# Performance work log

Measured on AMD Instinct MI355X. Metric: run time of the kernel, lower is better.

The kernel has to match this reference:

```python
"""One inference step of a hybrid bidirectional diffusion / flow-matching backbone.

Four interleaved trunk layers; layer l uses token mixer (l mod 3):
  0: multi-head latent attention (low-rank compressed KV, decoupled rotary key, 2-D axial rotary on latents)
  1: bidirectional S5 diagonal complex state-space layer (groups of 16 channels -> 64-dim complex state), GLU
  2: bidirectional gated linear attention (low-rank data-dependent gate, chunked form)
Each mixer branch carries a SiLU gate path of the branch width (Mamba-style widening); no separate channel mixer.
Each sub-layer: RMSNorm -> adaLN shift/scale -> mixer -> RMSNorm -> adaLN gate -> residual add.
Context tokens are modulated by c_ctx and read only context; latent tokens are modulated by c and read
latent + cached context (attention: one softmax over both; scans: start from the final context state).

Inputs:
  x_prompt        (BATCH, SEQ, D_MODEL)        context tokens of new requests
  x_sample        (DEC_BATCH, DEC_SEQ, D_MODEL) noisy latent tokens (grid rows = DEC_SEQ // GRID_W)
  cache_mla_ckv   (DEC_BATCH, N_A, PAST_LEN, KV_LORA)  normalised compressed context KV latents
  cache_mla_krope (DEC_BATCH, N_A, PAST_LEN, QK_ROPE)  context rotary keys (no position applied)
  state_s5        (DEC_BATCH, N_B, 2, S5_GROUPS, S5_STATE, 2)  final context S5 states [dir, ..., re/im]
  state_gla       (DEC_BATCH, N_C, 2, GLA_HEADS, GLA_DK, GLA_DV) final context GLA states per direction
  c (DEC_BATCH, D_MODEL), c_ctx (D_MODEL,), then weights.
Returns the tuple:
  (y_prompt (BATCH, SEQ, D_MODEL),
   y_sample (DEC_BATCH, DEC_SEQ, D_MODEL),
   new_mla_ckv (BATCH, N_A, SEQ, KV_LORA),
   new_mla_krope (BATCH, N_A, SEQ, QK_ROPE),
   new_state_s5 (BATCH, N_B, 2, S5_GROUPS, S5_STATE, 2),
   new_state_gla (BATCH, N_C, 2, GLA_HEADS, GLA_DK, GLA_DV))
"""
import math
import jax
import jax.numpy as jnp
from jax import lax
import numpy as np

D_MODEL = 2048
BATCH = 16
SEQ = 256
DEPTH = 4
DEC_BATCH = 8
DEC_SEQ = 1024
PAST_LEN = 256

GRID_W = 64
N_MIXERS = 3
N_A = (DEPTH + 2) // 3
N_B = (DEPTH + 1) // 3
N_C = DEPTH // 3
NORM_EPS = 1e-6

MLA_HEADS = 16
QK_NOPE = 128
QK_ROPE = 64
V_HEAD = 128
KV_LORA = 512
MLA_WIDTH = MLA_HEADS * V_HEAD
MLA_NQ = MLA_HEADS * (QK_NOPE + QK_ROPE)
MLA_IN = MLA_NQ + KV_LORA + QK_ROPE + MLA_WIDTH
ROPE_BASE = 10000.0
Q_BLOCK = 128

S5_WIDTH = D_MODEL
S5_GROUP = 16
S5_GROUPS = S5_WIDTH // S5_GROUP
S5_STATE = 64
DT_MIN = 1e-3
DT_MAX = 1e-1

GLA_HEADS = 4
GLA_DK = D_MODEL // 2 // GLA_HEADS
GLA_DV = D_MODEL // GLA_HEADS
GATE_RANK = 16
GATE_NORM = 16.0
GLA_CHUNK = 64
GLA_NK = GLA_HEADS * GLA_DK
GLA_NV = GLA_HEADS * GLA_DV
GLA_IN = 2 * GLA_NK + 2 * GLA_NV + 2 * GATE_RANK


def rms_norm(x, g):
    xf = x.astype(jnp.float32)
    y = xf * lax.rsqrt(jnp.mean(xf * xf, axis=-1, keepdims=True) + NORM_EPS)
    return (y * g.astype(jnp.float32)).astype(x.dtype)


def ada_modulation(cond, w, b):
    m = jax.nn.silu(cond) @ w + b
    shift, scale, gate = jnp.split(m[:, None, :], 3, axis=-1)
    return shift, scale, gate


def axial_rope_angles(n_tok):
    rows = n_tok // GRID_W
    row = jnp.repeat(jnp.arange(rows), GRID_W).astype(jnp.float32)
    col = jnp.tile(jnp.arange(GRID_W), rows).astype(jnp.float32)
    half = QK_ROPE // 2
    inv_freq = 1.0 / (ROPE_BASE ** (jnp.arange(0, half, 2, dtype=jnp.float32) / half))
    return row[:, None] * inv_freq, col[:, None] * inv_freq


def rotate_half_pairs(x, ang):
    x1, x2 = jnp.split(x, 2, axis=-1)
    cos = jnp.cos(ang)[:, None, :].astype(x.dtype)
    sin = jnp.sin(ang)[:, None, :].astype(x.dtype)
    return jnp.concatenate([x1 * cos - x2 * sin, x1 * sin + x2 * cos], axis=-1)


def apply_axial_rope(x, ang_row, ang_col):
    xr, xc = jnp.split(x, 2, axis=-1)
    return jnp.concatenate([rotate_half_pairs(xr, ang_row), rotate_half_pairs(xc, ang_col)], axis=-1)


def blocked_attention(q, k, v):
    b, s, h, dq = q.shape
    nb = s // Q_BLOCK
    scale = dq ** -0.5
    qb = q.reshape(b, nb, Q_BLOCK, h, dq).transpose(1, 0, 2, 3, 4)

    def one_block(qi):
        sc = jnp.einsum('bqhd,bkhd->bhqk', qi, k).astype(jnp.float32) * scale
        p = jax.nn.softmax(sc, axis=-1).astype(v.dtype)
        return jnp.einsum('bhqk,bkhd->bqhd', p, v)

    o = lax.map(one_block, qb)
    return o.transpose(1, 0, 2, 3, 4).reshape(b, s, h, v.shape[-1])


def mla_project(h, w_in, kv_norm):
    b, t, _ = h.shape
    q, ckv, krope, gate = jnp.split(h @ w_in, [MLA_NQ, MLA_NQ + KV_LORA, MLA_NQ + KV_LORA + QK_ROPE], axis=-1)
    q = q.reshape(b, t, MLA_HEADS, QK_NOPE + QK_ROPE)
    return q, rms_norm(ckv, kv_norm), krope, gate


def mla_keys_values(ckv, krope, w_ukv):
    b, t, _ = ckv.shape
    kv = (ckv @ w_ukv).reshape(b, t, MLA_HEADS, QK_NOPE + V_HEAD)
    k_nope, v = jnp.split(kv, [QK_NOPE], axis=-1)
    k_rope = jnp.broadcast_to(krope[:, :, None, :], (b, t, MLA_HEADS, QK_ROPE))
    return jnp.concatenate([k_nope, k_rope], axis=-1), v


def mla_output(o, gate, w_out):
    b, t = o.shape[:2]
    return (o.reshape(b, t, MLA_WIDTH) * jax.nn.silu(gate)) @ w_out


def mla_context(h, w_in, kv_norm, w_ukv, w_out):
    q, ckv, krope, gate = mla_project(h, w_in, kv_norm)
    k, v = mla_keys_values(ckv, krope, w_ukv)
    return mla_output(blocked_attention(q, k, v), gate, w_out), ckv, krope


def mla_latent(h, ckv_ctx, krope_ctx, w_in, kv_norm, w_ukv, w_out):
    ang_r, ang_c = axial_rope_angles(h.shape[1])
    q, ckv, krope, gate = mla_project(h, w_in, kv_norm)
    q_nope, q_rope = jnp.split(q, [QK_NOPE], axis=-1)
    q = jnp.concatenate([q_nope, apply_axial_rope(q_rope, ang_r, ang_c)], axis=-1)
    krope = apply_axial_rope(krope[:, :, None, :], ang_r, ang_c)[:, :, 0]
    ckv_all = jnp.concatenate([ckv, ckv_ctx.astype(ckv.dtype)], axis=1)
    krope_all = jnp.concatenate([krope, krope_ctx.astype(krope.dtype)], axis=1)
    k, v = mla_keys_values(ckv_all, krope_all, w_ukv)
    return mla_output(blocked_attention(q, k, v), gate, w_out)


def s5_discretise(a_re, a_im, log_dt, b_re, b_im):
    a = lax.complex(a_re.astype(jnp.float32), a_im.astype(jnp.float32))
    dt = jnp.exp(log_dt.astype(jnp.float32))[:, None]
    a_bar = jnp.exp(a * dt)
    bmat = lax.complex(b_re.astype(jnp.float32), b_im.astype(jnp.float32))
    b_bar = ((a_bar - 1.0) / a)[..., None] * bmat
    return a_bar, b_bar


def s5_scan(u, a_bar, b_bar, cmat, h0, reverse):
    length = u.shape[1]
    edge = -1 if reverse else 0
    bu = jnp.einsum('gnp,blgp->blgn', b_bar, u)
    bu = bu.at[:, edge].add(a_bar * h0)
    a = jnp.broadcast_to(a_bar, (1, length) + a_bar.shape)

    def combine(e1, e2):
        a1, b1 = e1
        a2, b2 = e2
        return a2 * a1, a2 * b1 + b2

    _, states = lax.associative_scan(combine, (a, bu), reverse=reverse, axis=1)
    y = jnp.einsum('gpn,blgn->blgp', cmat, states).real
    return y, states[:, edge]


def s5_mixer(h, h0, w_in, a_re, a_im, log_dt, b_re, b_im, c_re, c_im, d, w_glu, b_glu, w_out):
    bsz, length, _ = h.shape
    u, gate = jnp.split(h @ w_in, 2, axis=-1)
    uf = u.astype(jnp.float32)
    ug = uf.reshape(bsz, length, S5_GROUPS, S5_GROUP)
    y = d.astype(jnp.float32) * uf
    finals = []
    for di in range(2):
        a_bar, b_bar = s5_discretise(a_re[di], a_im[di], log_dt[di], b_re[di], b_im[di])
        cmat = lax.complex(c_re[di].astype(jnp.float32), c_im[di].astype(jnp.float32))
        h_init = lax.complex(h0[:, di, ..., 0].astype(jnp.float32), h0[:, di, ..., 1].astype(jnp.float32))
        yd, hf = s5_scan(ug, a_bar, b_bar, cmat, h_init, reverse=(di == 1))
        y = y + yd.reshape(bsz, length, S5_WIDTH)
        finals.append(jnp.stack([hf.real, hf.imag], axis=-1))
    y = jax.nn.gelu(y).astype(h.dtype)
    y = y * jax.nn.sigmoid(y @ w_glu + b_glu)
    out = (y * jax.nn.silu(gate)) @ w_out
    return out, jnp.stack(finals, axis=1)


def gla_direction(q, k, v, g, s0):
    bsz, length, nh, dk = q.shape
    dv = v.shape[-1]
    nc = length // GLA_CHUNK

    def chunks(x):
        return x.reshape(bsz, nc, GLA_CHUNK, nh, x.shape[-1])

    qc, kc, vc, gc = chunks(q), chunks(k), chunks(v), chunks(g)
    bcum = jnp.cumsum(gc, axis=2)
    blast = bcum[:, :, -1:]
    q_t = qc * jnp.exp(bcum)
    k_t = kc * jnp.exp(-bcum)
    k_d = kc * jnp.exp(blast - bcum)
    mask = jnp.tril(jnp.ones((GLA_CHUNK, GLA_CHUNK), dtype=bool))
    att = jnp.where(mask, jnp.einsum('bnchk,bnshk->bnhcs', q_t, k_t), 0.0)
    o_intra = jnp.einsum('bnhcs,bnshv->bnchv', att, vc)

    def step(s, xs):
        qn, kn, vn, dn = xs
        o = jnp.einsum('bchk,bhkv->bchv', qn, s)
        s = dn[..., None] * s + jnp.einsum('bchk,bchv->bhkv', kn, vn)
        return s, o

    xs = (q_t.swapaxes(0, 1), k_d.swapaxes(0, 1), vc.swapaxes(0, 1), jnp.exp(blast[:, :, 0]).swapaxes(0, 1))
    s_fin, o_inter = lax.scan(step, s0, xs)
    o = o_intra + o_inter.swapaxes(0, 1)
    return o.reshape(bsz, length, nh, dv), s_fin


def gla_mixer(h, s0, w_in, w_g2, b_g, norm_g, w_out):
    bsz, length, _ = h.shape
    q, k, v, r, glr = jnp.split(h @ w_in, [GLA_NK, 2 * GLA_NK, 2 * GLA_NK + GLA_NV, 2 * GLA_NK + 2 * GLA_NV], axis=-1)
    q = q.astype(jnp.float32).reshape(bsz, length, GLA_HEADS, GLA_DK) * (GLA_DK ** -0.5)
    k = k.astype(jnp.float32).reshape(bsz, length, GLA_HEADS, GLA_DK)
    v = v.astype(jnp.float32).reshape(bsz, length, GLA_HEADS, GLA_DV)
    glr = glr.astype(jnp.float32).reshape(bsz, length, 2, GATE_RANK)
    o = jnp.zeros((bsz, length, GLA_HEADS, GLA_DV), jnp.float32)
    finals = []
    for di in range(2):
        g = jax.nn.log_sigmoid(glr[:, :, di] @ w_g2[di].astype(jnp.float32) + b_g[di].astype(jnp.float32)) / GATE_NORM
        g = g.reshape(bsz, length, GLA_HEADS, GLA_DK)
        rev = (lambda a: jnp.flip(a, axis=1)) if di == 1 else (lambda a: a)
        od, sf = gla_direction(rev(q), rev(k), rev(v), rev(g), s0[:, di].astype(jnp.float32))
        o = o + rev(od)
        finals.append(sf)
    o = rms_norm(o, norm_g).reshape(bsz, length, GLA_NV).astype(h.dtype)
    out = (o * jax.nn.silu(r)) @ w_out
    return out, jnp.stack(finals, axis=1)


def setup_inputs(seed: int = 0) -> dict:
    key = jax.random.key(seed)
    keys = iter(jax.random.split(key, 48))
    f32 = jnp.float32

    def nrm(shape, scale=1.0):
        return jax.random.normal(next(keys), shape, f32) * scale

    x_prompt = nrm((BATCH, SEQ, D_MODEL))
    x_sample = nrm((DEC_BATCH, DEC_SEQ, D_MODEL))
    cache_mla_ckv = nrm((DEC_BATCH, N_A, PAST_LEN, KV_LORA))
    cache_mla_krope = nrm((DEC_BATCH, N_A, PAST_LEN, QK_ROPE))
    state_s5 = nrm((DEC_BATCH, N_B, 2, S5_GROUPS, S5_STATE, 2), 0.5)
    state_gla = nrm((DEC_BATCH, N_C, 2, GLA_HEADS, GLA_DK, GLA_DV))
    c = nrm((DEC_BATCH, D_MODEL))
    c_ctx = nrm((D_MODEL,))
    ada_w = nrm((DEPTH, D_MODEL, 3 * D_MODEL), 0.5 * D_MODEL ** -0.5)
    ada_b = nrm((DEPTH, 3 * D_MODEL), 0.02)
    norm_pre = 1.0 + nrm((DEPTH, D_MODEL), 0.02)
    norm_post = 1.0 + nrm((DEPTH, D_MODEL), 0.02)
    mla_w_in = nrm((N_A, D_MODEL, MLA_IN), D_MODEL ** -0.5)
    mla_kv_norm = 1.0 + nrm((N_A, KV_LORA), 0.02)
    mla_w_ukv = nrm((N_A, KV_LORA, MLA_HEADS * (QK_NOPE + V_HEAD)), KV_LORA ** -0.5)
    mla_w_out = nrm((N_A, MLA_WIDTH, D_MODEL), MLA_WIDTH ** -0.5)
    s5_w_in = nrm((N_B, D_MODEL, 2 * S5_WIDTH), D_MODEL ** -0.5)
    s5_a_re = -0.5 + nrm((N_B, 2, S5_GROUPS, S5_STATE), 0.01)
    s5_a_im = np.pi * jnp.arange(S5_STATE, dtype=f32) + nrm((N_B, 2, S5_GROUPS, S5_STATE), 0.01)
    s5_log_dt = jax.random.uniform(next(keys), (N_B, 2, S5_GROUPS), f32, math.log(DT_MIN), math.log(DT_MAX))
    s5_b_re = nrm((N_B, 2, S5_GROUPS, S5_STATE, S5_GROUP), (2.0 * S5_GROUP) ** -0.5)
    s5_b_im = nrm((N_B, 2, S5_GROUPS, S5_STATE, S5_GROUP), (2.0 * S5_GROUP) ** -0.5)
    s5_c_re = nrm((N_B, 2, S5_GROUPS, S5_GROUP, S5_STATE), (2.0 * S5_STATE) ** -0.5)
    s5_c_im = nrm((N_B, 2, S5_GROUPS, S5_GROUP, S5_STATE), (2.0 * S5_STATE) ** -0.5)
    s5_d = nrm((N_B, S5_WIDTH), 0.5)
    s5_w_glu = nrm((N_B, S5_WIDTH, S5_WIDTH), S5_WIDTH ** -0.5)
    s5_b_glu = nrm((N_B, S5_WIDTH), 0.02)
    s5_w_out = nrm((N_B, S5_WIDTH, D_MODEL), S5_WIDTH ** -0.5)
    gla_w_in = nrm((N_C, D_MODEL, GLA_IN), D_MODEL ** -0.5)
    gla_w_g2 = nrm((N_C, 2, GATE_RANK, GLA_NK), GATE_RANK ** -0.5)
    gla_b_g = nrm((N_C, 2, GLA_NK), 0.02)
    gla_norm = 1.0 + nrm((N_C, GLA_DV), 0.02)
    gla_w_out = nrm((N_C, GLA_NV, D_MODEL), GLA_NV ** -0.5)
    return {
        'x_prompt': x_prompt, 'x_sample': x_sample,
        'cache_mla_ckv': cache_mla_ckv, 'cache_mla_krope': cache_mla_krope,
        'state_s5': state_s5, 'state_gla': state_gla,
        'c': c, 'c_ctx': c_ctx,
        'ada_w': ada_w, 'ada_b': ada_b, 'norm_pre': norm_pre, 'norm_post': norm_post,
        'mla_w_in': mla_w_in, 'mla_kv_norm': mla_kv_norm, 'mla_w_ukv': mla_w_ukv, 'mla_w_out': mla_w_out,
        's5_w_in': s5_w_in, 's5_a_re': s5_a_re, 's5_a_im': s5_a_im, 's5_log_dt': s5_log_dt,
        's5_b_re': s5_b_re, 's5_b_im': s5_b_im, 's5_c_re': s5_c_re, 's5_c_im': s5_c_im,
        's5_d': s5_d, 's5_w_glu': s5_w_glu, 's5_b_glu': s5_b_glu, 's5_w_out': s5_w_out,
        'gla_w_in': gla_w_in, 'gla_w_g2': gla_w_g2, 'gla_b_g': gla_b_g, 'gla_norm': gla_norm,
        'gla_w_out': gla_w_out,
    }


def reference(x_prompt, x_sample, cache_mla_ckv, cache_mla_krope, state_s5, state_gla, c, c_ctx,
              ada_w, ada_b, norm_pre, norm_post,
              mla_w_in, mla_kv_norm, mla_w_ukv, mla_w_out,
              s5_w_in, s5_a_re, s5_a_im, s5_log_dt, s5_b_re, s5_b_im, s5_c_re, s5_c_im,
              s5_d, s5_w_glu, s5_b_glu, s5_w_out,
              gla_w_in, gla_w_g2, gla_b_g, gla_norm, gla_w_out):
    ctx_batch = x_prompt.shape[0]
    xp, xs = x_prompt, x_sample
    ckv_out, krope_out, s5_out, gla_out = [], [], [], []
    for l in range(DEPTH):
        kind, j = l % N_MIXERS, l // N_MIXERS
        shift_p, scale_p, gate_p = ada_modulation(c_ctx[None, :], ada_w[l], ada_b[l])
        shift_s, scale_s, gate_s = ada_modulation(c, ada_w[l], ada_b[l])
        hp = rms_norm(xp, norm_pre[l]) * (1.0 + scale_p) + shift_p
        hs = rms_norm(xs, norm_pre[l]) * (1.0 + scale_s) + shift_s
        if kind == 0:
            wts = (mla_w_in[j], mla_kv_norm[j], mla_w_ukv[j], mla_w_out[j])
            op, ckv, krope = mla_context(hp, *wts)
            os_ = mla_latent(hs, cache_mla_ckv[:, j], cache_mla_krope[:, j], *wts)
            ckv_out.append(ckv)
            krope_out.append(krope)
        elif kind == 1:
            wts = (s5_w_in[j], s5_a_re[j], s5_a_im[j], s5_log_dt[j], s5_b_re[j], s5_b_im[j],
                   s5_c_re[j], s5_c_im[j], s5_d[j], s5_w_glu[j], s5_b_glu[j], s5_w_out[j])
            zero_state = jnp.zeros((ctx_batch, 2, S5_GROUPS, S5_STATE, 2), jnp.float32)
            op, st = s5_mixer(hp, zero_state, *wts)
            os_, _ = s5_mixer(hs, state_s5[:, j], *wts)
            s5_out.append(st)
        else:
            wts = (gla_w_in[j], gla_w_g2[j], gla_b_g[j], gla_norm[j], gla_w_out[j])
            zero_state = jnp.zeros((ctx_batch, 2, GLA_HEADS, GLA_DK, GLA_DV), jnp.float32)
            op, st = gla_mixer(hp, zero_state, *wts)
            os_, _ = gla_mixer(hs, state_gla[:, j], *wts)
            gla_out.append(st)
        xp = xp + gate_p * rms_norm(op, norm_post[l])
        xs = xs + gate_s * rms_norm(os_, norm_post[l])
    y_prompt = xp
    y_sample = xs
    new_mla_ckv = jnp.stack(ckv_out, axis=1)
    new_mla_krope = jnp.stack(krope_out, axis=1)
    new_state_s5 = jnp.stack(s5_out, axis=1)
    new_state_gla = jnp.stack(gla_out, axis=1)
    return (y_prompt, y_sample, new_mla_ckv, new_mla_krope, new_state_s5, new_state_gla)
```

## Files before the change

kernel.hip:

```cpp
#include <hip/hip_runtime.h>
#include <hip/hip_cooperative_groups.h>
#include <stdint.h>
#include <cstdio>
namespace cg = cooperative_groups;

#ifndef COOP
#define COOP 1
#endif

typedef unsigned short u16;
typedef short bf16x8 __attribute__((ext_vector_type(8)));
typedef short s16x4 __attribute__((ext_vector_type(4)));
typedef float f32x16 __attribute__((ext_vector_type(16)));
typedef float f32x4 __attribute__((ext_vector_type(4)));
typedef float f32x2 __attribute__((ext_vector_type(2)));
typedef unsigned u32x4 __attribute__((ext_vector_type(4)));
typedef unsigned u32x2 __attribute__((ext_vector_type(2)));
typedef __bf16 bfv2 __attribute__((ext_vector_type(2)));
#define DI __device__ __forceinline__
#define MFMA32(a, b, c) __builtin_amdgcn_mfma_f32_32x32x16_bf16((a), (b), (c), 0, 0, 0)

constexpr int D = 2048, NTOK = 12288, NCTX = 4096;
constexpr float EPS = 1e-6f;
constexpr size_t OUT_CKV = 25165824, OUT_KROPE = 29360128, OUT_S5 = 29884416, OUT_GLA = 30408704;
constexpr size_t WS_BAR = 0;
constexpr size_t WS_WT_MLA_IN = 16384;
constexpr size_t WS_WT_MLA_UKV = WS_WT_MLA_IN + 2ull * 5760 * 2048 * 2;
constexpr size_t WS_WT_MLA_OUT = WS_WT_MLA_UKV + 2ull * 4096 * 512 * 2;
constexpr size_t WS_WT_S5_IN = WS_WT_MLA_OUT + 2ull * 2048 * 2048 * 2;
constexpr size_t WS_WT_S5_GLU = WS_WT_S5_IN + 4096ull * 2048 * 2;
constexpr size_t WS_WT_S5_OUT = WS_WT_S5_GLU + 2048ull * 2048 * 2;
constexpr size_t WS_WT_GLA_IN = WS_WT_S5_OUT + 2048ull * 2048 * 2;
constexpr size_t WS_WT_GLA_OUT = WS_WT_GLA_IN + 6272ull * 2048 * 2;
constexpr size_t WS_MOD = WS_WT_GLA_OUT + 2048ull * 2048 * 2;
constexpr size_t WS_H = WS_MOD + 4ull * 9 * 6144 * 4;
constexpr size_t WS_OP = WS_H + 12288ull * 2048 * 2;
constexpr size_t WS_SCR = WS_OP + 12288ull * 2048 * 4;
constexpr size_t A_QB = WS_SCR;
constexpr size_t A_CKVRAW = A_QB + 12288ull * 3072 * 2;
constexpr size_t A_CKVALL = A_CKVRAW + 12288ull * 512 * 4;
constexpr size_t A_SGATE = A_CKVALL + 14336ull * 512 * 2;
constexpr size_t A_KB = A_SGATE + 12288ull * 2048 * 2;
constexpr size_t A_VT = A_KB + 14336ull * 16 * 192 * 2;
constexpr size_t B_U = WS_SCR;
constexpr size_t B_SGATE = B_U + 12288ull * 2048 * 4;
constexpr size_t B_YB = B_SGATE + 12288ull * 2048 * 2;
constexpr size_t B_Z = B_YB + 12288ull * 2048 * 4;
constexpr size_t C_QG = WS_SCR;
constexpr size_t C_KG = C_QG + 12288ull * 1024 * 2;
constexpr size_t C_VT = C_KG + 12288ull * 1024 * 2;
constexpr size_t C_SGATE = C_VT + 12288ull * 2048 * 2;
constexpr size_t C_GLR = C_SGATE + 12288ull * 2048 * 2;
constexpr size_t C_QT = C_GLR + 12288ull * 32 * 4;
constexpr size_t C_KT = C_QT + 2ull * 12288 * 1024 * 2;
constexpr size_t C_KDT = C_KT + 2ull * 12288 * 1024 * 2;
constexpr size_t C_DN = C_KDT + 2ull * 12288 * 1024 * 2;
constexpr size_t C_OB = C_DN + 2ull * 192 * 1024 * 4;

struct Params {
  const float *x_prompt, *x_sample, *cache_ckv, *cache_krope, *state_s5, *state_gla, *c, *c_ctx;
  const float *ada_w, *ada_b, *norm_pre, *norm_post;
  const float *mla_w_in, *mla_kv_norm, *mla_w_ukv, *mla_w_out;
  const float *s5_w_in, *s5_a_re, *s5_a_im, *s5_log_dt, *s5_b_re, *s5_b_im, *s5_c_re, *s5_c_im, *s5_d, *s5_w_glu, *s5_b_glu, *s5_w_out;
  const float *gla_w_in, *gla_w_g2, *gla_b_g, *gla_norm, *gla_w_out;
  float* out;
  char* ws;
};

DI unsigned pk2(float a, float b) { f32x2 v; v.x = a; v.y = b; bfv2 r = __builtin_convertvector(v, bfv2); return __builtin_bit_cast(unsigned, r); }
DI u16 f2bf(float a) { return (u16)(pk2(a, 0.f) & 0xffffu); }
DI float bf2f(u16 v) { return __uint_as_float(((unsigned)v) << 16); }
DI float bflo(unsigned v) { return __uint_as_float(v << 16); }
DI float bfhi(unsigned v) { return __uint_as_float(v & 0xffff0000u); }
DI float siluf(float x) { return x / (1.f + __expf(-x)); }
DI float sigmf(float x) { return 1.f / (1.f + __expf(-x)); }
DI f32x4 ld_bf4(const u16* p) { const u32x2 v = *(const u32x2*)p; f32x4 o = {bflo(v.x), bfhi(v.x), bflo(v.y), bfhi(v.y)}; return o; }
DI int crow(int reg, int h) { return (reg & 3) + 8 * (reg >> 2) + 4 * h; }
DI void st_bf4(u16* p, float a, float b, float c, float d) { u32x2 v; v.x = pk2(a, b); v.y = pk2(c, d); *(u32x2*)p = v; }
DI bf16x8 pack8(const f32x16& x, int s) {
  u32x4 p;
  p.x = pk2(x[8 * s + 0], x[8 * s + 1]); p.y = pk2(x[8 * s + 2], x[8 * s + 3]);
  p.z = pk2(x[8 * s + 4], x[8 * s + 5]); p.w = pk2(x[8 * s + 6], x[8 * s + 7]);
  return __builtin_bit_cast(bf16x8, p);
}
DI bf16x8 cat4(s16x4 lo, s16x4 hi) { return __builtin_shufflevector(lo, hi, 0, 1, 2, 3, 4, 5, 6, 7); }
DI float wave_sum(float v) {
#pragma unroll
  for (int o = 32; o >= 1; o >>= 1) v += __shfl_xor(v, o);
  return v;
}
DI int tid_() { int t = threadIdx.x; asm volatile("" : "+v"(t)); return t; }
DI int cond_of(int T) { return T < NCTX ? 8 : ((T - NCTX) >> 10); }
DI int kvrow_of(int T) { return T < NCTX ? T : NCTX + ((T - NCTX) >> 10) * 1280 + ((T - NCTX) & 1023); }

DI void ada_phase(const Params& p, float* smem) {
  const int tid = tid_();
  float* mod = (float*)(p.ws + WS_MOD);
  for (int it = blockIdx.x; it < 384; it += gridDim.x) {
    const int l = it / 96, n0 = (it % 96) * 64;
    __syncthreads();
    for (int i = tid; i < 9 * 2048; i += 256) { const int cd = i >> 11, k = i & 2047; const float v = cd < 8 ? p.c[cd * 2048 + k] : p.c_ctx[k]; smem[i] = siluf(v); }
    __syncthreads();
    const int c4 = tid & 15, ks = tid >> 4;
    const float* w = p.ada_w + (size_t)l * 2048 * 6144 + n0 + c4 * 4;
    float acc[9][4];
#pragma unroll
    for (int cd = 0; cd < 9; ++cd)
#pragma unroll
      for (int e = 0; e < 4; ++e) acc[cd][e] = 0.f;
#pragma unroll 4
    for (int kk = 0; kk < 128; ++kk) {
      const int k = ks * 128 + kk;
      const f32x4 wv = __builtin_nontemporal_load((const f32x4*)(w + (size_t)k * 6144));
#pragma unroll
      for (int cd = 0; cd < 9; ++cd) {
        const float s = smem[cd * 2048 + k];
#pragma unroll
        for (int e = 0; e < 4; ++e) acc[cd][e] += s * wv[e];
      }
    }
    __syncthreads();
#pragma unroll
    for (int cd = 0; cd < 9; ++cd)
#pragma unroll
      for (int e = 0; e < 4; ++e) smem[(ks * 9 + cd) * 64 + c4 * 4 + e] = acc[cd][e];
    __syncthreads();
    for (int o = tid; o < 576; o += 256) {
      const int cd = o >> 6, col = o & 63;
      float s = 0.f;
#pragma unroll
      for (int k2 = 0; k2 < 16; ++k2) s += smem[(k2 * 9 + cd) * 64 + col];
      mod[(size_t)(l * 9 + cd) * 6144 + n0 + col] = s + p.ada_b[l * 6144 + n0 + col];
    }
  }
  __syncthreads();
}

DI void transpose_job(const float* __restrict__ src, u16* __restrict__ dst, int K, int N, int Npad, float* tile) {
  const int tid = tid_();
  const int nkt = K / 64, total = nkt * (Npad / 64);
  for (int t = blockIdx.x; t < total; t += gridDim.x) {
    const int k0 = (t % nkt) * 64, n0 = (t / nkt) * 64;
    const int c = tid & 63, r0 = tid >> 6;
#pragma unroll
    for (int i = 0; i < 16; ++i) { const int r = r0 + 4 * i; tile[r * 65 + c] = (n0 + c < N) ? src[(size_t)(k0 + r) * N + n0 + c] : 0.f; }
    __syncthreads();
    const int n = tid >> 2, ks = (tid & 3) * 16;
    u32x4 v0, v1;
    v0.x = pk2(tile[(ks + 0) * 65 + n], tile[(ks + 1) * 65 + n]); v0.y = pk2(tile[(ks + 2) * 65 + n], tile[(ks + 3) * 65 + n]);
    v0.z = pk2(tile[(ks + 4) * 65 + n], tile[(ks + 5) * 65 + n]); v0.w = pk2(tile[(ks + 6) * 65 + n], tile[(ks + 7) * 65 + n]);
    v1.x = pk2(tile[(ks + 8) * 65 + n], tile[(ks + 9) * 65 + n]); v1.y = pk2(tile[(ks + 10) * 65 + n], tile[(ks + 11) * 65 + n]);
    v1.z = pk2(tile[(ks + 12) * 65 + n], tile[(ks + 13) * 65 + n]); v1.w = pk2(tile[(ks + 14) * 65 + n], tile[(ks + 15) * 65 + n]);
    u16* d = dst + (size_t)(n0 + n) * K + k0 + ks;
    *(u32x4*)d = v0; *(u32x4*)(d + 8) = v1;
    __syncthreads();
  }
}

DI void phase0(const Params& p, char* smem) {
  ada_phase(p, (float*)smem);
  float* tile = (float*)smem;
  char* ws = p.ws;
  for (int j = 0; j < 2; ++j) {
    transpose_job(p.mla_w_in + (size_t)j * 2048 * 5696, (u16*)(ws + WS_WT_MLA_IN) + (size_t)j * 5760 * 2048, 2048, 5696, 5760, tile);
    transpose_job(p.mla_w_ukv + (size_t)j * 512 * 4096, (u16*)(ws + WS_WT_MLA_UKV) + (size_t)j * 4096 * 512, 512, 4096, 4096, tile);
    transpose_job(p.mla_w_out + (size_t)j * 2048 * 2048, (u16*)(ws + WS_WT_MLA_OUT) + (size_t)j * 2048 * 2048, 2048, 2048, 2048, tile);
  }
  transpose_job(p.s5_w_in, (u16*)(ws + WS_WT_S5_IN), 2048, 4096, 4096, tile);
  transpose_job(p.s5_w_glu, (u16*)(ws + WS_WT_S5_GLU), 2048, 2048, 2048, tile);
  transpose_job(p.s5_w_out, (u16*)(ws + WS_WT_S5_OUT), 2048, 2048, 2048, tile);
  transpose_job(p.gla_w_in, (u16*)(ws + WS_WT_GLA_IN), 2048, 6176, 6272, tile);
  transpose_job(p.gla_w_out, (u16*)(ws + WS_WT_GLA_OUT), 2048, 2048, 2048, tile);
}

DI void norm_phase(const Params& p, int l, bool first) {
  const int lane = tid_() & 63, wv = tid_() >> 6;
  const float* mod = (const float*)(p.ws + WS_MOD);
  const u16* OP = (const u16*)(p.ws + WS_OP);
  u16* H = (u16*)(p.ws + WS_H);
  for (int T = blockIdx.x * 4 + wv; T < NTOK; T += gridDim.x * 4) {
    const int cd = cond_of(T);
    const float* xin = T < NCTX ? p.x_prompt + (size_t)T * D : p.x_sample + (size_t)(T - NCTX) * D;
    float* xrow = p.out + (size_t)T * D;
    f32x4 x[8];
    if (first) {
#pragma unroll
      for (int j = 0; j < 8; ++j) x[j] = *(const f32x4*)(xin + (j * 64 + lane) * 4);
    } else {
      const float* xold = (l == 1) ? xin : xrow;
      const u16* op = OP + (size_t)T * D;
      f32x4 o[8];
      float ss = 0.f;
#pragma unroll
      for (int j = 0; j < 8; ++j) { o[j] = ld_bf4(op + (j * 64 + lane) * 4); ss += o[j][0] * o[j][0] + o[j][1] * o[j][1] + o[j][2] * o[j][2] + o[j][3] * o[j][3]; }
      ss = wave_sum(ss);
      const float rstd = rsqrtf(ss * (1.f / D) + EPS);
      const float* npost = p.norm_post + (l - 1) * D;
      const float* gate = mod + (size_t)((l - 1) * 9 + cd) * 6144 + 4096;
#pragma unroll
      for (int j = 0; j < 8; ++j) {
        const int col = (j * 64 + lane) * 4;
        const f32x4 xo = *(const f32x4*)(xold + col), np = *(const f32x4*)(npost + col), g = *(const f32x4*)(gate + col);
        x[j] = xo + g * (o[j] * rstd * np);
        *(f32x4*)(xrow + col) = x[j];
      }
    }
    if (l < 4) {
      float ss = 0.f;
#pragma unroll
      for (int j = 0; j < 8; ++j) ss += x[j][0] * x[j][0] + x[j][1] * x[j][1] + x[j][2] * x[j][2] + x[j][3] * x[j][3];
      ss = wave_sum(ss);
      const float rstd = rsqrtf(ss * (1.f / D) + EPS);
      const float* npre = p.norm_pre + l * D;
      const float* sh = mod + (size_t)(l * 9 + cd) * 6144;
      u16* hrow = H + (size_t)T * D;
#pragma unroll
      for (int j = 0; j < 8; ++j) {
        const int col = (j * 64 + lane) * 4;
        const f32x4 np = *(const f32x4*)(npre + col), s1 = *(const f32x4*)(sh + col), sc = *(const f32x4*)(sh + 2048 + col);
        const f32x4 hv = x[j] * rstd * np * (1.f + sc) + s1;
        st_bf4(hrow + col, hv[0], hv[1], hv[2], hv[3]);
      }
    }
  }
}

template <bool SWAP, class Epi>
DI void gemm_tile(const int w, const u16* __restrict__ A, int lda, const u16* __restrict__ Bt, int ldb, int K, int m0, int n0, const Epi& epi, char* smem) {
  u16* As = (u16*)smem;
  u16* Bs = As + 256 * 72;
  const int tid = tid_(), lane = tid & 63, r = lane & 31, h = lane >> 5;
  const int wm = w >> 1, wn = w & 1;
  const int lrow = tid >> 3, lseg = tid & 7;
  const __amdgpu_buffer_rsrc_t Ars = __builtin_amdgcn_make_buffer_rsrc((void*)(A + (size_t)m0 * lda), 0, 0x7fffffff, 0x00020000);
  const __amdgpu_buffer_rsrc_t Brs = __builtin_amdgcn_make_buffer_rsrc((void*)(Bt + (size_t)n0 * ldb), 0, 0x7fffffff, 0x00020000);
  const int aoff = (lrow * lda + lseg * 8) * 2, boff = (lrow * ldb + lseg * 8) * 2;
  u32x4 ra[8], rb[4];
  f32x16 acc[4][2];
#pragma unroll
  for (int i = 0; i < 4; ++i)
#pragma unroll
    for (int j = 0; j < 2; ++j)
#pragma unroll
      for (int e = 0; e < 16; ++e) acc[i][j][e] = 0.f;
#define GT_GL(K0) { _Pragma("unroll") for (int q = 0; q < 8; ++q) ra[q] = __builtin_bit_cast(u32x4, __builtin_amdgcn_raw_buffer_load_b128(Ars, aoff, (32 * q * lda + (K0)) * 2, 0)); \
                    _Pragma("unroll") for (int q = 0; q < 4; ++q) rb[q] = __builtin_bit_cast(u32x4, __builtin_amdgcn_raw_buffer_load_b128(Brs, boff, (32 * q * ldb + (K0)) * 2, 0)); }
#define GT_LS() { _Pragma("unroll") for (int q = 0; q < 8; ++q) *(u32x4*)(As + (lrow + 32 * q) * 72 + lseg * 8) = ra[q]; \
                  _Pragma("unroll") for (int q = 0; q < 4; ++q) *(u32x4*)(Bs + (lrow + 32 * q) * 72 + lseg * 8) = rb[q]; }
  const int nk = K >> 6;
  GT_GL(0);
  __syncthreads();
  GT_LS();
  __syncthreads();
  const u16* as = As + (wm * 128 + r) * 72 + h * 8;
  const u16* bs = Bs + (wn * 64 + r) * 72 + h * 8;
  for (int kt = 0; kt < nk; ++kt) {
    { const int k1 = (kt + 1 < nk ? kt + 1 : kt) << 6; GT_GL(k1); }
    __builtin_amdgcn_sched_barrier(0);
#pragma unroll
    for (int ks = 0; ks < 4; ++ks) {
      bf16x8 b[2];
#pragma unroll
      for (int j = 0; j < 2; ++j) b[j] = *(const bf16x8*)(bs + j * 32 * 72 + ks * 16);
#pragma unroll
      for (int i = 0; i < 4; ++i) {
        const bf16x8 a = *(const bf16x8*)(as + i * 32 * 72 + ks * 16);
#pragma unroll
        for (int j = 0; j < 2; ++j) acc[i][j] = SWAP ? MFMA32(b[j], a, acc[i][j]) : MFMA32(a, b[j], acc[i][j]);
      }
    }
    __syncthreads();
    GT_LS();
    __syncthreads();
  }
#undef GT_GL
#undef GT_LS
  int lane2;
  asm volatile("v_mbcnt_lo_u32_b32 %0, -1, 0\n\tv_mbcnt_hi_u32_b32 %0, -1, %0" : "=v"(lane2));
  const int r2 = lane2 & 31, h2 = lane2 >> 5;
#pragma unroll
  for (int i = 0; i < 4; ++i)
#pragma unroll
    for (int j = 0; j < 2; ++j) epi(m0 + wm * 128 + i * 32, n0 + wn * 64 + j * 32, acc[i][j], r2, h2);
}

template <class F>
DI void for_tiles(int MT, int NT, const F& f) {
  const int G = gridDim.x;
  if ((G & 7) == 0 && (MT & 7) == 0) {
    const int G8 = G >> 3, xcd = blockIdx.x & 7, loc = blockIdx.x >> 3;
    const int SM = MT >> 3, SN = (NT + 7) >> 3, total = SM * SN * 64;
    for (int i = 0;; ++i) {
      const int u = (i * 8 + xcd) * G8 + loc;
      if (u >= total) break;
      const int sup = u >> 6, win = u & 63;
      const int mt = (sup % SM) * 8 + (win & 7), nt = (sup / SM) * 8 + (win >> 3);
      if (nt < NT) f(mt, nt);
    }
  } else {
    for (int t = blockIdx.x; t < MT * NT; t += G) f(t % MT, t / MT);
  }
}

DI void rope16(f32x16& v, int pos, int h) {
#pragma unroll
  for (int g = 0; g < 2; ++g)
#pragma unroll
    for (int e = 0; e < 4; ++e) {
      const int f = 8 * g + 4 * h + e;
      const float invf = exp2f(-(float)f * 0.83048202372184058696f);
      const float rev = ((float)pos * invf) * 0.15915494309189533577f;
      const float sn = __builtin_amdgcn_sinf(rev), cs = __builtin_amdgcn_cosf(rev);
      const float x1 = v[4 * g + e], x2 = v[4 * (g + 2) + e];
      v[4 * g + e] = x1 * cs - x2 * sn;
      v[4 * (g + 2) + e] = x1 * sn + x2 * cs;
    }
}

DI void mla_g1(const Params& p, int j, char* smem) {
  char* ws = p.ws;
  const u16* H = (const u16*)(ws + WS_H);
  const u16* Wt = (const u16*)(ws + WS_WT_MLA_IN) + (size_t)j * 5760 * 2048;
  auto epi = [&](int tm, int tn, const f32x16& acc, int r, int h) {
    char* ws2 = p.ws;
    u16* QB = (u16*)(ws2 + A_QB); float* CKVRAW = (float*)(ws2 + A_CKVRAW); u16* SG = (u16*)(ws2 + A_SGATE); u16* KB = (u16*)(ws2 + A_KB);
    float* okr = p.out + OUT_KROPE;
    const int m = tm + r;
    if (tn < 3072) {
      const int within = tn % 192;
      f32x16 v = acc;
      if (within >= 128 && m >= NCTX) { const int tl = (m - NCTX) & 1023; rope16(v, within < 160 ? (tl >> 6) : (tl & 63), h); }
#pragma unroll
      for (int g = 0; g < 4; ++g) st_bf4(QB + (size_t)m * 3072 + tn + 8 * g + 4 * h, v[4 * g], v[4 * g + 1], v[4 * g + 2], v[4 * g + 3]);
    } else if (tn < 3584) {
#pragma unroll
      for (int g = 0; g < 4; ++g) { f32x4 o = {acc[4 * g], acc[4 * g + 1], acc[4 * g + 2], acc[4 * g + 3]}; *(f32x4*)(CKVRAW + (size_t)m * 512 + (tn - 3072) + 8 * g + 4 * h) = o; }
    } else if (tn < 3648) {
      f32x16 v = acc;
      const int c0 = tn - 3584;
      if (m >= NCTX) { const int tl = (m - NCTX) & 1023; rope16(v, c0 == 0 ? (tl >> 6) : (tl & 63), h); }
      else {
        const int b = m >> 8, t = m & 255;
#pragma unroll
        for (int g = 0; g < 4; ++g) { f32x4 o = {v[4 * g], v[4 * g + 1], v[4 * g + 2], v[4 * g + 3]}; *(f32x4*)(okr + ((size_t)(b * 2 + j) * 256 + t) * 64 + c0 + 8 * g + 4 * h) = o; }
      }
      const size_t R = kvrow_of(m);
      for (int hd = 0; hd < 16; ++hd)
#pragma unroll
        for (int g = 0; g < 4; ++g) st_bf4(KB + (R * 16 + hd) * 192 + 128 + c0 + 8 * g + 4 * h, v[4 * g], v[4 * g + 1], v[4 * g + 2], v[4 * g + 3]);
    } else if (tn < 5696) {
#pragma unroll
      for (int g = 0; g < 4; ++g) st_bf4(SG + (size_t)m * 2048 + (tn - 3648) + 8 * g + 4 * h, siluf(acc[4 * g]), siluf(acc[4 * g + 1]), siluf(acc[4 * g + 2]), siluf(acc[4 * g + 3]));
    }
  };
  const int wv_ = __builtin_amdgcn_readfirstlane(tid_() >> 6);
  for_tiles(48, 45, [&](int mt, int nt) { gemm_tile<true>(wv_, H, 2048, Wt, 2048, 2048, mt * 256, nt * 128, epi, smem); });
}

DI void mla_a2(const Params& p, int j) {
  char* ws = p.ws;
  const int lane = tid_() & 63, wv = tid_() >> 6;
  const float* CKVRAW = (const float*)(ws + A_CKVRAW); u16* CKVALL = (u16*)(ws + A_CKVALL); u16* KB = (u16*)(ws + A_KB);
  const float* kvn = p.mla_kv_norm + j * 512;
  float* ockv = p.out + OUT_CKV;
  for (int R = blockIdx.x * 4 + wv; R < 14336; R += gridDim.x * 4) {
    int T = -1, cb = 0, ct = 0;
    if (R < NCTX) T = R;
    else { const int r2 = R - NCTX; cb = r2 / 1280; const int tp = r2 - cb * 1280; if (tp < 1024) T = NCTX + cb * 1024 + tp; else ct = tp - 1024; }
    u16* dst = CKVALL + (size_t)R * 512;
    if (T >= 0) {
      const float* src = CKVRAW + (size_t)T * 512;
      const f32x4 a = *(const f32x4*)(src + lane * 4), b = *(const f32x4*)(src + 256 + lane * 4);
      float ss = a[0] * a[0] + a[1] * a[1] + a[2] * a[2] + a[3] * a[3] + b[0] * b[0] + b[1] * b[1] + b[2] * b[2] + b[3] * b[3];
      ss = wave_sum(ss);
      const float rstd = rsqrtf(ss * (1.f / 512.f) + EPS);
      const f32x4 g0 = *(const f32x4*)(kvn + lane * 4), g1 = *(const f32x4*)(kvn + 256 + lane * 4);
      const f32x4 y0 = a * rstd * g0, y1 = b * rstd * g1;
      st_bf4(dst + lane * 4, y0[0], y0[1], y0[2], y0[3]);
      st_bf4(dst + 256 + lane * 4, y1[0], y1[1], y1[2], y1[3]);
      if (T < NCTX) {
        float* o = ockv + ((size_t)((T >> 8) * 2 + j) * 256 + (T & 255)) * 512;
        *(f32x4*)(o + lane * 4) = y0; *(f32x4*)(o + 256 + lane * 4) = y1;
      }
    } else {
      const float* src = p.cache_ckv + ((size_t)(cb * 2 + j) * 256 + ct) * 512;
      const f32x4 a = *(const f32x4*)(src + lane * 4), b = *(const f32x4*)(src + 256 + lane * 4);
      st_bf4(dst + lane * 4, a[0], a[1], a[2], a[3]);
      st_bf4(dst + 256 + lane * 4, b[0], b[1], b[2], b[3]);
      const float kr = p.cache_krope[((size_t)(cb * 2 + j) * 256 + ct) * 64 + lane];
      const u16 kb = f2bf(kr);
      for (int hd = 0; hd < 16; ++hd) KB[((size_t)R * 16 + hd) * 192 + 128 + lane] = kb;
    }
  }
}

DI void mla_g2(const Params& p, int j, char* smem) {
  char* ws = p.ws;
  const u16* CKVALL = (const u16*)(ws + A_CKVALL);
  const u16* Wt = (const u16*)(ws + WS_WT_MLA_UKV) + (size_t)j * 4096 * 512;
  u16* KB = (u16*)(ws + A_KB); u16* VT = (u16*)(ws + A_VT);
  auto epiK = [&](int tm, int tn, const f32x16& acc, int r, int h) {
    const size_t R = tm + r; const int hd = tn >> 8, wi = tn & 255;
#pragma unroll
    for (int g = 0; g < 4; ++g) st_bf4(KB + (R * 16 + hd) * 192 + wi + 8 * g + 4 * h, acc[4 * g], acc[4 * g + 1], acc[4 * g + 2], acc[4 * g + 3]);
  };
  auto epiV = [&](int tm, int tn, const f32x16& acc, int r, int h) {
    const int n = tn + r; const int hd = n >> 8, d = (n & 255) - 128;
    size_t base; int nkeys, key0;
    if (tm < NCTX) { base = (size_t)(tm >> 8) * 256 * 2048; nkeys = 256; key0 = tm & 255; }
    else { const int r2 = tm - NCTX; const int b = r2 / 1280; base = (size_t)NCTX * 2048 + (size_t)b * 1280 * 2048; nkeys = 1280; key0 = r2 - b * 1280; }
    u16* dst = VT + base + (size_t)(hd * 128 + d) * nkeys + key0;
#pragma unroll
    for (int g = 0; g < 4; ++g) st_bf4(dst + 8 * g + 4 * h, acc[4 * g], acc[4 * g + 1], acc[4 * g + 2], acc[4 * g + 3]);
  };
  const int wv_ = __builtin_amdgcn_readfirstlane(tid_() >> 6);
  for_tiles(56, 32, [&](int mt, int nt) {
    if ((nt & 1) == 0) gemm_tile<true>(wv_, CKVALL, 512, Wt, 512, 512, mt * 256, nt * 128, epiK, smem);
    else gemm_tile<false>(wv_, CKVALL, 512, Wt, 512, 512, mt * 256, nt * 128, epiV, smem);
  });
}

DI void mla_attn(const Params& p, char* smem) {
  char* ws = p.ws;
  const u16* QB = (const u16*)(ws + A_QB); const u16* KB = (const u16*)(ws + A_KB); const u16* VT = (const u16*)(ws + A_VT); const u16* SG = (const u16*)(ws + A_SGATE);
  u16* OG = (u16*)(ws + WS_H);
  char* Ks = smem;
  char* Vs = smem + 25600;
  const int tid = tid_();
  const int lane = tid & 63, w = tid >> 6, r = lane & 31, h = lane >> 5;
  const float SC = 0.07216878364870322f * 1.4426950408889634f;
  for (int it = blockIdx.x; it < 1536; it += gridDim.x) {
    int head, T0, R0, nkeys; size_t vbase;
    if (it < 1024) { const int b = it >> 7; head = (it >> 3) & 15; T0 = NCTX + b * 1024 + (it & 7) * 128; R0 = NCTX + b * 1280; nkeys = 1280; vbase = (size_t)NCTX * 2048 + (size_t)b * 1280 * 2048; }
    else { const int i2 = it - 1024; const int b = i2 >> 5; head = (i2 >> 1) & 15; T0 = b * 256 + (i2 & 1) * 128; R0 = b * 256; nkeys = 256; vbase = (size_t)b * 256 * 2048; }
    T0 += w * 32;
    bf16x8 qf[12];
    const u16* qp = QB + (size_t)(T0 + r) * 3072 + head * 192 + 8 * h;
#pragma unroll
    for (int ks = 0; ks < 12; ++ks) qf[ks] = *(const bf16x8*)(qp + ks * 16);
    f32x16 O[4];
#pragma unroll
    for (int dt = 0; dt < 4; ++dt)
#pragma unroll
      for (int e = 0; e < 16; ++e) O[dt][e] = 0.f;
    float mrun = -INFINITY, lrun = 0.f;
    const u16* kg = KB + ((size_t)R0 * 16 + head) * 192;
    const u16* vg = VT + vbase + (size_t)(head * 128) * nkeys;
    u32x4 rk[6], rv[4];
    const __amdgpu_buffer_rsrc_t Krs = __builtin_amdgcn_make_buffer_rsrc((void*)kg, 0, 0x7fffffff, 0x00020000);
    const __amdgpu_buffer_rsrc_t Vrs = __builtin_amdgcn_make_buffer_rsrc((void*)vg, 0, 0x7fffffff, 0x00020000);
    const int kvo = (tid >> 2) * 6144 + (tid & 3) * 16;
    const int vvo = (tid >> 3) * nkeys * 2 + (tid & 7) * 16;
#define AT_LOAD(KT0) { _Pragma("unroll") for (int i = 0; i < 6; ++i) rk[i] = __builtin_bit_cast(u32x4, __builtin_amdgcn_raw_buffer_load_b128(Krs, kvo + 64 * i, (KT0) * 6144, 0)); \
                       _Pragma("unroll") for (int i = 0; i < 4; ++i) rv[i] = __builtin_bit_cast(u32x4, __builtin_amdgcn_raw_buffer_load_b128(Vrs, vvo, (32 * i * nkeys + (KT0)) * 2, 0)); }
#define AT_STORE() { _Pragma("unroll") for (int i = 0; i < 6; ++i) *(u32x4*)(Ks + (tid >> 2) * 400 + ((tid & 3) + 4 * i) * 16) = rk[i]; \
                     _Pragma("unroll") for (int i = 0; i < 4; ++i) { const int sg = tid & 7; char* d = Vs + ((tid >> 3) + 32 * i) * 144 + (sg >> 1) * 32 + (sg & 1) * 8; \
                       u32x2 lo, hi; lo.x = rv[i].x; lo.y = rv[i].y; hi.x = rv[i].z; hi.y = rv[i].w; *(u32x2*)d = lo; *(u32x2*)(d + 16) = hi; } }
    AT_LOAD(0);
    __syncthreads();
    AT_STORE();
    __syncthreads();
    for (int kt0 = 0; kt0 < nkeys; kt0 += 64) {
      { const int kn = kt0 + 64 < nkeys ? kt0 + 64 : kt0; AT_LOAD(kn); }
#pragma unroll
      for (int sub = 0; sub < 2; ++sub) {
        f32x16 S;
#pragma unroll
        for (int e = 0; e < 16; ++e) S[e] = 0.f;
#pragma unroll
        for (int ks = 0; ks < 12; ++ks) { const bf16x8 kf = *(const bf16x8*)(Ks + (sub * 32 + r) * 400 + ks * 32 + h * 16); S = MFMA32(kf, qf[ks], S); }
        float mx = -INFINITY;
#pragma unroll
        for (int e = 0; e < 16; ++e) { S[e] *= SC; mx = fmaxf(mx, S[e]); }
        mx = fmaxf(mx, __shfl_xor(mx, 32));
        const float mnew = fmaxf(mrun, mx);
        const float alpha = __builtin_amdgcn_exp2f(mrun - mnew);
        mrun = mnew;
        float ps = 0.f;
#pragma unroll
        for (int e = 0; e < 16; ++e) { S[e] = __builtin_amdgcn_exp2f(S[e] - mnew); ps += S[e]; }
        lrun = lrun * alpha + ps;
#pragma unroll
        for (int dt = 0; dt < 4; ++dt)
#pragma unroll
          for (int e = 0; e < 16; ++e) O[dt][e] *= alpha;
#pragma unroll
        for (int s = 0; s < 2; ++s) {
          const bf16x8 pf = pack8(S, s);
#pragma unroll
          for (int dt = 0; dt < 4; ++dt) {
            const bf16x8 vf = *(const bf16x8*)(Vs + (dt * 32 + r) * 144 + (sub * 2 + s) * 32 + h * 16);
            O[dt] = MFMA32(vf, pf, O[dt]);
          }
        }
      }
      __syncthreads();
      AT_STORE();
      __syncthreads();
    }
#undef AT_LOAD
#undef AT_STORE
    lrun += __shfl_xor(lrun, 32);
    const float inv = 1.f / lrun;
#pragma unroll
    for (int dt = 0; dt < 4; ++dt)
#pragma unroll
      for (int g = 0; g < 4; ++g) {
        const size_t o = (size_t)(T0 + r) * 2048 + head * 128 + dt * 32 + 8 * g + 4 * h;
        const u32x2 sg = *(const u32x2*)(SG + o);
        st_bf4(OG + o, O[dt][4 * g] * inv * bflo(sg.x), O[dt][4 * g + 1] * inv * bfhi(sg.x), O[dt][4 * g + 2] * inv * bflo(sg.y), O[dt][4 * g + 3] * inv * bfhi(sg.y));
      }
  }
}

DI void gemm_out(const Params& p, const u16* A, const u16* Wt, char* smem) {
  u16* OP = (u16*)(p.ws + WS_OP);
  auto epi = [&](int tm, int tn, const f32x16& acc, int r, int h) {
    const size_t m = tm + r;
#pragma unroll
    for (int g = 0; g < 4; ++g) st_bf4(OP + m * 2048 + tn + 8 * g + 4 * h, acc[4 * g], acc[4 * g + 1], acc[4 * g + 2], acc[4 * g + 3]);
  };
  const int wv_ = __builtin_amdgcn_readfirstlane(tid_() >> 6);
  for_tiles(48, 16, [&](int mt, int nt) { gemm_tile<true>(wv_, A, 2048, Wt, 2048, 2048, mt * 256, nt * 128, epi, smem); });
}

DI void s5_g1(const Params& p, char* smem) {
  char* ws = p.ws;
  const u16* H = (const u16*)(ws + WS_H); const u16* Wt = (const u16*)(ws + WS_WT_S5_IN);
  u16* U = (u16*)(ws + B_U); u16* SG = (u16*)(ws + B_SGATE);
  auto epi = [&](int tm, int tn, const f32x16& acc, int r, int h) {
    const size_t m = tm + r;
    if (tn < 2048) {
#pragma unroll
      for (int g = 0; g < 4; ++g) st_bf4(U + m * 2048 + tn + 8 * g + 4 * h, acc[4 * g], acc[4 * g + 1], acc[4 * g + 2], acc[4 * g + 3]);
    } else {
#pragma unroll
      for (int g = 0; g < 4; ++g) st_bf4(SG + m * 2048 + (tn - 2048) + 8 * g + 4 * h, siluf(acc[4 * g]), siluf(acc[4 * g + 1]), siluf(acc[4 * g + 2]), siluf(acc[4 * g + 3]));
    }
  };
  const int wv_ = __builtin_amdgcn_readfirstlane(tid_() >> 6);
  for_tiles(48, 32, [&](int mt, int nt) { gemm_tile<true>(wv_, H, 2048, Wt, 2048, 2048, mt * 256, nt * 128, epi, smem); });
}

DI void s5_scan(const Params& p, char* smem) {
  char* ws = p.ws;
  const u16* U = (const u16*)(ws + B_U);
  u16* YF = (u16*)(ws + WS_OP); u16* YB = (u16*)(ws + B_YB);
  const int tid = tid_();
  const int lane = tid & 63;
  const int w = __builtin_amdgcn_readfirstlane(tid >> 6);
  char* Hs = smem + w * 12800;
  char* BUs = Hs + 4352;
  const int pcol = lane & 15, quad = lane >> 4;
  for (int it = blockIdx.x * 4 + w; it < 6144; it += gridDim.x * 4) {
    const int dir = it & 1; int rest = it >> 1;
    const bool lat = rest < 1024;
    int b, g, L, T0;
    if (lat) { b = rest >> 7; g = rest & 127; L = 1024; T0 = NCTX + b * 1024; }
    else { rest -= 1024; b = rest >> 7; g = rest & 127; L = 256; T0 = b * 256; }
    const int n = lane;
    const int pidx = (dir * 128 + g) * 64 + n;
    const float are = p.s5_a_re[pidx], aim = p.s5_a_im[pidx];
    const float dt = __expf(p.s5_log_dt[dir * 128 + g]);
    const float mag = __expf(are * dt), rev = (aim * dt) * 0.15915494309189533577f;
    const float abr = mag * __builtin_amdgcn_cosf(rev), abi = mag * __builtin_amdgcn_sinf(rev);
    const float nr = abr - 1.f, ni = abi, den = 1.f / (are * are + aim * aim);
    const float cr = (nr * are + ni * aim) * den, ci = (ni * are - nr * aim) * den;
    {
      const float* br = p.s5_b_re + (size_t)pidx * 16; const float* bi = p.s5_b_im + (size_t)pidx * 16;
      u32x4 re0, re1, im0, im1;
      {
        const f32x4 x0 = *(const f32x4*)(br), x1 = *(const f32x4*)(br + 4), x2 = *(const f32x4*)(br + 8), x3 = *(const f32x4*)(br + 12);
        const f32x4 y0 = *(const f32x4*)(bi), y1 = *(const f32x4*)(bi + 4), y2 = *(const f32x4*)(bi + 8), y3 = *(const f32x4*)(bi + 12);
        const f32x4 r0 = cr * x0 - ci * y0, r1 = cr * x1 - ci * y1, r2 = cr * x2 - ci * y2, r3 = cr * x3 - ci * y3;
        const f32x4 i0 = cr * y0 + ci * x0, i1 = cr * y1 + ci * x1, i2 = cr * y2 + ci * x2, i3 = cr * y3 + ci * x3;
        re0.x = pk2(r0[0], r0[1]); re0.y = pk2(r0[2], r0[3]); re0.z = pk2(r1[0], r1[1]); re0.w = pk2(r1[2], r1[3]);
        re1.x = pk2(r2[0], r2[1]); re1.y = pk2(r2[2], r2[3]); re1.z = pk2(r3[0], r3[1]); re1.w = pk2(r3[2], r3[3]);
        im0.x = pk2(i0[0], i0[1]); im0.y = pk2(i0[2], i0[3]); im0.z = pk2(i1[0], i1[1]); im0.w = pk2(i1[2], i1[3]);
        im1.x = pk2(i2[0], i2[1]); im1.y = pk2(i2[2], i2[3]); im1.z = pk2(i3[0], i3[1]); im1.w = pk2(i3[2], i3[3]);
      }
      char* d = BUs + n * 64;
      *(u32x4*)(d) = re0; *(u32x4*)(d + 16) = re1; *(u32x4*)(d + 32) = im0; *(u32x4*)(d + 48) = im1;
    }
    bf16x8 bfr[8];
#pragma unroll
    for (int nt = 0; nt < 8; ++nt) {
      u32x4 v = {0u, 0u, 0u, 0u};
      if (quad < 2) v = *(const u32x4*)(BUs + (16 * nt + pcol) * 32 + quad * 16);
      bfr[nt] = __builtin_bit_cast(bf16x8, v);
    }
    bf16x8 cf[4];
    {
      const float* c1 = p.s5_c_re + ((size_t)(dir * 128 + g) * 16 + pcol) * 64; const float* c2 = p.s5_c_im + ((size_t)(dir * 128 + g) * 16 + pcol) * 64;
#pragma unroll
      for (int s = 0; s < 4; ++s) {
        const f32x4 x = *(const f32x4*)(c1 + 16 * s + 4 * quad), y = *(const f32x4*)(c2 + 16 * s + 4 * quad);
        u32x4 pk; pk.x = pk2(x[0], -y[0]); pk.y = pk2(x[1], -y[1]); pk.z = pk2(x[2], -y[2]); pk.w = pk2(x[3], -y[3]);
        cf[s] = __builtin_bit_cast(bf16x8, pk);
      }
    }
    float hr = 0.f, hi = 0.f;
    if (lat) { const float* s0 = p.state_s5 + ((size_t)((b * 2 + dir) * 128 + g) * 64 + n) * 2; hr = s0[0]; hi = s0[1]; }
    u16* Y = dir ? YB : YF;
    const int t0 = dir ? L - 1 : 0, tstep = dir ? -1 : 1;
    const u16* ub = U + (size_t)T0 * 2048 + g * 16 + (quad & 1) * 8;
    u32x4 ua = {0u, 0u, 0u, 0u};
    if (quad < 2) ua = *(const u32x4*)(ub + (size_t)(t0 + tstep * pcol) * 2048);
    for (int s0_ = 0; s0_ < L; s0_ += 16) {
      const int tchunk = t0 + tstep * s0_;
      const bf16x8 af = __builtin_bit_cast(bf16x8, ua);
      if (s0_ + 16 < L && quad < 2) ua = *(const u32x4*)(ub + (size_t)(tchunk + tstep * (16 + pcol)) * 2048);
#pragma unroll
      for (int nt = 0; nt < 8; ++nt) {
        f32x4 z = {0.f, 0.f, 0.f, 0.f};
        z = __builtin_amdgcn_mfma_f32_16x16x32_bf16(af, bfr[nt], z, 0, 0, 0);
#pragma unroll
        for (int i = 0; i < 4; ++i) *(float*)(BUs + (4 * quad + i) * 528 + (16 * nt + pcol) * 4) = z[i];
      }
#pragma unroll 4
      for (int row = 0; row < 16; ++row) {
        const f32x2 bu = *(const f32x2*)(BUs + row * 528 + n * 8);
        const float nhr = abr * hr - abi * hi + bu.x, nhi = abr * hi + abi * hr + bu.y;
        hr = nhr; hi = nhi;
        if (!lat && s0_ == 0 && row == 0) { float* so = p.out + OUT_S5 + ((size_t)((b * 2 + dir) * 128 + g) * 64 + n) * 2; so[0] = hr; so[1] = hi; }
        *(unsigned*)(Hs + row * 272 + n * 4) = pk2(hr, hi);
      }
      f32x4 yacc = {0.f, 0.f, 0.f, 0.f};
#pragma unroll
      for (int s = 0; s < 4; ++s) {
        const bf16x8 hf = *(const bf16x8*)(Hs + pcol * 272 + s * 64 + quad * 16);
        yacc = __builtin_amdgcn_mfma_f32_16x16x32_bf16(hf, cf[s], yacc, 0, 0, 0);
      }
#pragma unroll
      for (int i = 0; i < 4; ++i) { const int tok = tchunk + tstep * (4 * quad + i); Y[(size_t)(T0 + tok) * 2048 + g * 16 + pcol] = f2bf(yacc[i]); }
    }
  }
}

DI float gelu_tanh(float x) {
  const float t = 0.7978845608028654f * (x + 0.044715f * x * x * x);
  const float e = __expf(2.f * t);
  const float th = 1.f - 2.f / (e + 1.f);
  return 0.5f * x * (1.f + th);
}

DI void s5_combine(const Params& p) {
  char* ws = p.ws;
  const u16* U = (const u16*)(ws + B_U); const u16* YF = (const u16*)(ws + WS_OP); const u16* YB = (const u16*)(ws + B_YB);
  u16* YG = (u16*)(ws + WS_H);
  const size_t n4 = (size_t)NTOK * 2048 / 4;
  for (size_t i = (size_t)blockIdx.x * 256 + tid_(); i < n4; i += (size_t)gridDim.x * 256) {
    const int col = (int)((i * 4) & 2047);
    const f32x4 u = ld_bf4(U + i * 4), a = ld_bf4(YF + i * 4), b = ld_bf4(YB + i * 4), d = *(const f32x4*)(p.s5_d + col);
    const f32x4 y = d * u + a + b;
    st_bf4(YG + i * 4, gelu_tanh(y[0]), gelu_tanh(y[1]), gelu_tanh(y[2]), gelu_tanh(y[3]));
  }
}

DI void s5_g2(const Params& p, char* smem) {
  char* ws = p.ws;
  const u16* YG = (const u16*)(ws + WS_H); const u16* Wt = (const u16*)(ws + WS_WT_S5_GLU); const u16* SG = (const u16*)(ws + B_SGATE);
  u16* Z = (u16*)(ws + B_Z);
  auto epi = [&](int tm, int tn, const f32x16& acc, int r, int h) {
    const size_t m = tm + r;
#pragma unroll
    for (int g = 0; g < 4; ++g) {
      const int n = tn + 8 * g + 4 * h;
      const f32x4 bg = *(const f32x4*)(p.s5_b_glu + n);
      const u32x2 yv = *(const u32x2*)(YG + m * 2048 + n), sg = *(const u32x2*)(SG + m * 2048 + n);
      st_bf4(Z + m * 2048 + n, bflo(yv.x) * sigmf(acc[4 * g] + bg[0]) * bflo(sg.x), bfhi(yv.x) * sigmf(acc[4 * g + 1] + bg[1]) * bfhi(sg.x),
             bflo(yv.y) * sigmf(acc[4 * g + 2] + bg[2]) * bflo(sg.y), bfhi(yv.y) * sigmf(acc[4 * g + 3] + bg[3]) * bfhi(sg.y));
    }
  };
  const int wv_ = __builtin_amdgcn_readfirstlane(tid_() >> 6);
  for_tiles(48, 16, [&](int mt, int nt) { gemm_tile<true>(wv_, YG, 2048, Wt, 2048, 2048, mt * 256, nt * 128, epi, smem); });
}

DI void gla_g1(const Params& p, char* smem) {
  char* ws = p.ws;
  const u16* H = (const u16*)(ws + WS_H); const u16* Wt = (const u16*)(ws + WS_WT_GLA_IN);
  u16* VT = (u16*)(ws + C_VT);
  auto epi = [&](int tm, int tn, const f32x16& acc, int r, int h) {
    char* ws2 = p.ws;
    u16* QG = (u16*)(ws2 + C_QG); u16* KG = (u16*)(ws2 + C_KG); u16* SG = (u16*)(ws2 + C_SGATE); float* GLR = (float*)(ws2 + C_GLR);
    const size_t m = tm + r;
    if (tn < 1024) {
#pragma unroll
      for (int g = 0; g < 4; ++g) st_bf4(QG + m * 1024 + tn + 8 * g + 4 * h, acc[4 * g] * 0.0625f, acc[4 * g + 1] * 0.0625f, acc[4 * g + 2] * 0.0625f, acc[4 * g + 3] * 0.0625f);
    } else if (tn < 2048) {
#pragma unroll
      for (int g = 0; g < 4; ++g) st_bf4(KG + m * 1024 + (tn - 1024) + 8 * g + 4 * h, acc[4 * g], acc[4 * g + 1], acc[4 * g + 2], acc[4 * g + 3]);
    } else if (tn >= 4096 && tn < 6144) {
#pragma unroll
      for (int g = 0; g < 4; ++g) st_bf4(SG + m * 2048 + (tn - 4096) + 8 * g + 4 * h, siluf(acc[4 * g]), siluf(acc[4 * g + 1]), siluf(acc[4 * g + 2]), siluf(acc[4 * g + 3]));
    } else if (tn == 6144) {
#pragma unroll
      for (int g = 0; g < 4; ++g) { f32x4 o = {acc[4 * g], acc[4 * g + 1], acc[4 * g + 2], acc[4 * g + 3]}; *(f32x4*)(GLR + m * 32 + 8 * g + 4 * h) = o; }
    }
  };
  auto epiV = [&](int tm, int tn, const f32x16& acc, int r, int h) {
    const int dv = tn - 2048 + r;
    u16* dst = VT + ((size_t)(tm >> 6) * 2048 + dv) * 64 + (tm & 63);
#pragma unroll
    for (int g = 0; g < 4; ++g) st_bf4(dst + 8 * g + 4 * h, acc[4 * g], acc[4 * g + 1], acc[4 * g + 2], acc[4 * g + 3]);
  };
  const int wv_ = __builtin_amdgcn_readfirstlane(tid_() >> 6);
  for_tiles(48, 49, [&](int mt, int nt) {
    if (nt >= 16 && nt < 32) gemm_tile<false>(wv_, H, 2048, Wt, 2048, 2048, mt * 256, nt * 128, epiV, smem);
    else gemm_tile<true>(wv_, H, 2048, Wt, 2048, 2048, mt * 256, nt * 128, epi, smem);
  });
}

DI float logsigf(float z) { return fminf(z, 0.f) - __logf(1.f + __expf(-fabsf(z))); }

DI void gla_gate(const Params& p, float* smem) {
  char* ws = p.ws;
  const u16* QG = (const u16*)(ws + C_QG); const u16* KG = (const u16*)(ws + C_KG); const float* GLR = (const float*)(ws + C_GLR);
  u16* QT = (u16*)(ws + C_QT); u16* KT = (u16*)(ws + C_KT); u16* KDT = (u16*)(ws + C_KDT); float* DN = (float*)(ws + C_DN);
  const int tid = tid_();
  for (int it = blockIdx.x; it < 1536; it += gridDim.x) {
    const int dir = it & 1, hd = (it >> 1) & 3, c = it >> 3;
    const int ch = hd * 256 + tid;
    __syncthreads();
    for (int i = tid; i < 1024; i += 256) smem[i] = GLR[(size_t)(c * 64 + (i >> 4)) * 32 + dir * 16 + (i & 15)];
    __syncthreads();
    float wg[16];
#pragma unroll
    for (int q = 0; q < 16; ++q) wg[q] = p.gla_w_g2[(size_t)(dir * 16 + q) * 1024 + ch];
    const float bg = p.gla_b_g[dir * 1024 + ch];
    float tot = 0.f;
    for (int i = 0; i < 64; ++i) {
      float z = bg;
#pragma unroll
      for (int q = 0; q < 16; ++q) z += smem[i * 16 + q] * wg[q];
      tot += logsigf(z) * 0.0625f;
    }
    DN[(size_t)(dir * 192 + c) * 1024 + ch] = __expf(tot);
    float run = 0.f;
    u16* kdrow = KDT + ((size_t)((dir * 192 + c) * 4 + hd) * 256 + tid) * 64;
    for (int i8 = 0; i8 < 8; ++i8) {
      float kdv[8];
#pragma unroll
      for (int e = 0; e < 8; ++e) {
        const int ii = i8 * 8 + e;
        const int i = dir ? 63 - ii : ii;
        float z = bg;
#pragma unroll
        for (int q = 0; q < 16; ++q) z += smem[i * 16 + q] * wg[q];
        run += logsigf(z) * 0.0625f;
        const size_t T = (size_t)c * 64 + i;
        const float q_ = bf2f(QG[T * 1024 + ch]), k_ = bf2f(KG[T * 1024 + ch]);
        QT[((size_t)dir * NTOK + T) * 1024 + ch] = f2bf(q_ * __expf(run));
        KT[((size_t)dir * NTOK + T) * 1024 + ch] = f2bf(k_ * __expf(-run));
        kdv[e] = k_ * __expf(tot - run);
      }
      u32x4 pk;
      if (dir) { pk.x = pk2(kdv[7], kdv[6]); pk.y = pk2(kdv[5], kdv[4]); pk.z = pk2(kdv[3], kdv[2]); pk.w = pk2(kdv[1], kdv[0]); }
      else { pk.x = pk2(kdv[0], kdv[1]); pk.y = pk2(kdv[2], kdv[3]); pk.z = pk2(kdv[4], kdv[5]); pk.w = pk2(kdv[6], kdv[7]); }
      const int tb = dir ? 56 - i8 * 8 : i8 * 8;
      *(u32x4*)(kdrow + tb) = pk;
    }
  }
  __syncthreads();
}

DI void gla_main(const Params& p, char* smem) {
  char* ws = p.ws;
  const u16* QT = (const u16*)(ws + C_QT); const u16* KT = (const u16*)(ws + C_KT); const u16* KDT = (const u16*)(ws + C_KDT); const u16* VT = (const u16*)(ws + C_VT);
  const float* DN = (const float*)(ws + C_DN);
  u16* OF = (u16*)(ws + WS_OP); u16* OB = (u16*)(ws + C_OB);
  u16* att = (u16*)smem;
  const int lane = tid_() & 63, w = tid_() >> 6, r = lane & 31, h = lane >> 5;
  for (int it = blockIdx.x; it < 768; it += gridDim.x) {
    const bool lat = it < 256;
    const int i2 = lat ? it : it - 256;
    const int bs = i2 >> 5, hd = (i2 >> 3) & 3, dir = (i2 >> 2) & 1, sl = i2 & 3;
    const int nc = lat ? 16 : 4, T0 = lat ? NCTX + bs * 1024 : bs * 256;
    const int vcol0 = hd * 512 + sl * 128 + w * 32;
    f32x16 S[8];
    if (lat) {
      const float* s0 = p.state_gla + ((size_t)((bs * 2 + dir) * 4 + hd) * 256) * 512 + (sl * 128 + w * 32 + r);
#pragma unroll
      for (int mt = 0; mt < 8; ++mt)
#pragma unroll
        for (int e = 0; e < 16; ++e) S[mt][e] = s0[(size_t)(32 * mt + crow(e, h)) * 512];
    } else {
#pragma unroll
      for (int mt = 0; mt < 8; ++mt)
#pragma unroll
        for (int e = 0; e < 16; ++e) S[mt][e] = 0.f;
    }
    u16* OD = dir ? OB : OF;
    for (int cc = 0; cc < nc; ++cc) {
      const int c = dir ? nc - 1 - cc : cc;
      const int Tc = T0 + c * 64, cgx = Tc >> 6;
      const u16* qt = QT + ((size_t)dir * NTOK + Tc) * 1024 + hd * 256;
      const u16* kt = KT + ((size_t)dir * NTOK + Tc) * 1024 + hd * 256;
      const u16* kdT = KDT + ((size_t)((dir * 192 + cgx) * 4 + hd) * 256) * 64;
      const u16* vT = VT + ((size_t)cgx * 2048 + vcol0 + r) * 64;
      const float* dn = DN + (size_t)(dir * 192 + cgx) * 1024 + hd * 256;
      {
        f32x16 a;
#pragma unroll
        for (int e = 0; e < 16; ++e) a[e] = 0.f;
        const int ci = w >> 1, si = w & 1;
        const u16* qa = qt + (size_t)(32 * ci + r) * 1024 + 8 * h; const u16* kb = kt + (size_t)(32 * si + r) * 1024 + 8 * h;
#pragma unroll
        for (int ks = 0; ks < 16; ++ks) a = MFMA32(*(const bf16x8*)(qa + ks * 16), *(const bf16x8*)(kb + ks * 16), a);
#pragma unroll
        for (int e = 0; e < 16; ++e) {
          const int cr_ = 32 * ci + crow(e, h), sc_ = 32 * si + r;
          const bool keep = dir ? (sc_ >= cr_) : (sc_ <= cr_);
          att[cr_ * 72 + sc_] = keep ? f2bf(a[e]) : (u16)0;
        }
      }
      __syncthreads();
      f32x16 o[2];
#pragma unroll
      for (int q = 0; q < 2; ++q)
#pragma unroll
        for (int e = 0; e < 16; ++e) o[q][e] = 0.f;
#pragma unroll
      for (int mt = 0; mt < 8; ++mt)
#pragma unroll
        for (int s = 0; s < 2; ++s) {
          const bf16x8 sf = pack8(S[mt], s);
#pragma unroll
          for (int q = 0; q < 2; ++q) {
            const u16* qa = qt + (size_t)(32 * q + r) * 1024 + 32 * mt + 16 * s + 4 * h;
            const s16x4 lo = *(const s16x4*)qa, hi = *(const s16x4*)(qa + 8);
            o[q] = MFMA32(cat4(lo, hi), sf, o[q]);
          }
        }
      bf16x8 vf[4];
#pragma unroll
      for (int ks = 0; ks < 4; ++ks) vf[ks] = *(const bf16x8*)(vT + ks * 16 + 8 * h);
#pragma unroll
      for (int q = 0; q < 2; ++q)
#pragma unroll
        for (int ks = 0; ks < 4; ++ks) { const bf16x8 af = *(const bf16x8*)(att + (32 * q + r) * 72 + ks * 16 + 8 * h); o[q] = MFMA32(af, vf[ks], o[q]); }
#pragma unroll
      for (int q = 0; q < 2; ++q)
#pragma unroll
        for (int e = 0; e < 16; ++e) OD[(size_t)(Tc + 32 * q + crow(e, h)) * 2048 + vcol0 + r] = f2bf(o[q][e]);
#pragma unroll
      for (int mt = 0; mt < 8; ++mt) {
#pragma unroll
        for (int g = 0; g < 4; ++g) {
          const f32x4 d4 = *(const f32x4*)(dn + 32 * mt + 8 * g + 4 * h);
#pragma unroll
          for (int e = 0; e < 4; ++e) S[mt][4 * g + e] *= d4[e];
        }
#pragma unroll
        for (int ks = 0; ks < 4; ++ks) { const bf16x8 af = *(const bf16x8*)(kdT + (size_t)(32 * mt + r) * 64 + ks * 16 + 8 * h); S[mt] = MFMA32(af, vf[ks], S[mt]); }
      }
      __syncthreads();
    }
    if (!lat) {
      float* so = p.out + OUT_GLA + ((size_t)((bs * 2 + dir) * 4 + hd) * 256) * 512 + (sl * 128 + w * 32 + r);
#pragma unroll
      for (int mt = 0; mt < 8; ++mt)
#pragma unroll
        for (int e = 0; e < 16; ++e) so[(size_t)(32 * mt + crow(e, h)) * 512] = S[mt][e];
    }
  }
}

DI void gla_norm(const Params& p) {
  char* ws = p.ws;
  const u16* OF = (const u16*)(ws + WS_OP); const u16* OB = (const u16*)(ws + C_OB); const u16* SG = (const u16*)(ws + C_SGATE);
  u16* OG = (u16*)(ws + WS_H);
  const int lane = tid_() & 63, wv = tid_() >> 6;
  for (int T = blockIdx.x * 4 + wv; T < NTOK; T += gridDim.x * 4) {
    f32x4 x[8];
    float ss[4] = {0.f, 0.f, 0.f, 0.f};
#pragma unroll
    for (int j = 0; j < 8; ++j) {
      const size_t o = (size_t)T * 2048 + (j * 64 + lane) * 4;
      x[j] = ld_bf4(OF + o) + ld_bf4(OB + o);
      ss[j >> 1] += x[j][0] * x[j][0] + x[j][1] * x[j][1] + x[j][2] * x[j][2] + x[j][3] * x[j][3];
    }
#pragma unroll
    for (int q = 0; q < 4; ++q) ss[q] = rsqrtf(wave_sum(ss[q]) * (1.f / 512.f) + EPS);
#pragma unroll
    for (int j = 0; j < 8; ++j) {
      const int col = (j * 64 + lane) * 4;
      const size_t o = (size_t)T * 2048 + col;
      const f32x4 ng = *(const f32x4*)(p.gla_norm + (col & 511));
      const u32x2 sg = *(const u32x2*)(SG + o);
      const f32x4 y = x[j] * ss[j >> 1] * ng;
      st_bf4(OG + o, y[0] * bflo(sg.x), y[1] * bfhi(sg.x), y[2] * bflo(sg.y), y[3] * bfhi(sg.y));
    }
  }
}

#define XB_TMO      128
#define XB_XCNT(j)  (256  + 64 * (j))
#define XB_XSUB(j)  (1280 + 64 * (j))
#define XB_XGEN(j)  (2304 + 64 * (j))
#define XB_TOP      3328
#define XB_TOPGEN   3392
#define XCD_BAR_WORDS 3456
#define XB_SPIN_CAP (1u << 18)
#define LAS __attribute__((address_space(3)))
DI unsigned xb_ld(unsigned* p) { return __hip_atomic_load(p, __ATOMIC_RELAXED, __HIP_MEMORY_SCOPE_AGENT); }
DI unsigned xb_add(unsigned* p, unsigned v) { return __hip_atomic_fetch_add(p, v, __ATOMIC_RELAXED, __HIP_MEMORY_SCOPE_AGENT); }
DI unsigned xb_xcc_id() { return (unsigned)__builtin_amdgcn_s_getreg((3 << 11) | 20) & 0xFu; }
#define XB_SPIN(cond, bar) do { unsigned _sp = 0; while (cond) { __builtin_amdgcn_s_sleep(1); \
    if ((++_sp & 255u) == 0u) { if (xb_ld(&(bar)[XB_TMO])) break; if (_sp > XB_SPIN_CAP) { atomicAdd(&(bar)[XB_TMO], 1u); break; } } } } while (0)
struct XcdBarrier { unsigned* bar; unsigned x; volatile LAS unsigned* st; };
DI XcdBarrier xcd_barrier_post(unsigned* bar, volatile LAS unsigned* st) {
  XcdBarrier b; b.bar = bar; b.x = xb_xcc_id(); b.st = st;
  if (threadIdx.x == 0) (void)xb_add(&bar[XB_XCNT(b.x)], 1u);
  return b;
}
DI void xcd_barrier_complete(unsigned* bar, unsigned x, unsigned& nloc, unsigned& nx) {
  const unsigned G = gridDim.x * gridDim.y * gridDim.z;
  unsigned sum, cnt, mine, sp = 0u;
  for (;;) {
    sum = 0u; cnt = 0u; mine = 0u;
#pragma unroll
    for (unsigned j = 0; j < 16; ++j) { const unsigned c = xb_ld(&bar[XB_XCNT(j)]); sum += c; cnt += (c > 0u) ? 1u : 0u; mine = (j == x) ? c : mine; }
    if (sum == G) break;
    __builtin_amdgcn_s_sleep(1);
    if ((++sp & 255u) == 0u) { if (xb_ld(&bar[XB_TMO])) break; if (sp > XB_SPIN_CAP) { atomicAdd(&bar[XB_TMO], 1u); break; } }
  }
  nloc = mine > 0u ? mine : 1u; nx = cnt > 0u ? cnt : 1u;
}
DI void xcd_barrier(const XcdBarrier& b) {
  asm volatile("s_waitcnt vmcnt(0)" ::: "memory");
  __syncthreads();
  if (threadIdx.x == 0) {
    unsigned* bar = b.bar;
    __builtin_amdgcn_s_waitcnt(0);
    unsigned nloc = b.st[0], nx = b.st[1];
    if (nloc == 0u) { xcd_barrier_complete(bar, b.x, nloc, nx); b.st[0] = nloc; b.st[1] = nx; }
    const unsigned old = xb_add(&bar[XB_XSUB(b.x)], 1u);
    const unsigned gen = old / nloc;
    if (old + 1u == (gen + 1u) * nloc) {
      __builtin_amdgcn_fence(__ATOMIC_RELEASE, "agent");
      asm volatile("s_waitcnt vmcnt(0)" ::: "memory");
      const unsigned og = xb_add(&bar[XB_TOP], 1u);
      const unsigned tg = og / nx;
      if (og + 1u == (tg + 1u) * nx) xb_add(&bar[XB_TOPGEN], 1u);
      else XB_SPIN(xb_ld(&bar[XB_TOPGEN]) == tg, bar);
      __builtin_amdgcn_fence(__ATOMIC_ACQUIRE, "agent");
      xb_add(&bar[XB_XGEN(b.x)], 1u);
      asm volatile("s_waitcnt vmcnt(0)" ::: "memory");
    } else {
      XB_SPIN(xb_ld(&bar[XB_XGEN(b.x)]) == gen, bar);
      __builtin_amdgcn_fence(__ATOMIC_ACQUIRE, "agent");
      asm volatile("s_waitcnt vmcnt(0)" ::: "memory");
    }
  }
  __syncthreads();
}

constexpr int NPHASE = 26;
#ifndef DUPMASK
#define DUPMASK 0u
#endif
template <int PH>
DI void run_phase(const Params& p, char* smem) {
  char* ws = p.ws;
  if constexpr (PH == 0) phase0(p, smem);
  else if constexpr (PH == 1) norm_phase(p, 0, true);
  else if constexpr (PH == 2) mla_g1(p, 0, smem);
  else if constexpr (PH == 3) mla_a2(p, 0);
  else if constexpr (PH == 4) mla_g2(p, 0, smem);
  else if constexpr (PH == 5) mla_attn(p, smem);
  else if constexpr (PH == 6) gemm_out(p, (const u16*)(ws + WS_H), (const u16*)(ws + WS_WT_MLA_OUT), smem);
  else if constexpr (PH == 7) norm_phase(p, 1, false);
  else if constexpr (PH == 8) s5_g1(p, smem);
  else if constexpr (PH == 9) s5_scan(p, smem);
  else if constexpr (PH == 10) s5_combine(p);
  else if constexpr (PH == 11) s5_g2(p, smem);
  else if constexpr (PH == 12) gemm_out(p, (const u16*)(ws + B_Z), (const u16*)(ws + WS_WT_S5_OUT), smem);
  else if constexpr (PH == 13) norm_phase(p, 2, false);
  else if constexpr (PH == 14) gla_g1(p, smem);
  else if constexpr (PH == 15) gla_gate(p, (float*)smem);
  else if constexpr (PH == 16) gla_main(p, smem);
  else if constexpr (PH == 17) gla_norm(p);
  else if constexpr (PH == 18) gemm_out(p, (const u16*)(ws + WS_H), (const u16*)(ws + WS_WT_GLA_OUT), smem);
  else if constexpr (PH == 19) norm_phase(p, 3, false);
  else if constexpr (PH == 20) mla_g1(p, 1, smem);
  else if constexpr (PH == 21) mla_a2(p, 1);
  else if constexpr (PH == 22) mla_g2(p, 1, smem);
  else if constexpr (PH == 23) mla_attn(p, smem);
  else if constexpr (PH == 24) gemm_out(p, (const u16*)(ws + WS_H), (const u16*)(ws + WS_WT_MLA_OUT) + (size_t)2048 * 2048, smem);
  else if constexpr (PH == 25) norm_phase(p, 4, false);
}

template <int PH>
DI void run_from(const Params& p, char* smem, const XcdBarrier& xb) {
  run_phase<PH>(p, smem);
  if constexpr ((DUPMASK >> PH) & 1u) { __syncthreads(); run_phase<PH>(p, smem); }
  if constexpr (PH + 1 < NPHASE) { xcd_barrier(xb); run_from<PH + 1>(p, smem, xb); }
}

#if COOP
__global__ void __launch_bounds__(256, 2) mega(Params p) {
  __shared__ __attribute__((aligned(16))) char smem[73728];
  __shared__ uint4 xb_words;
  cg::grid_group grid = cg::this_grid();
  if (p.out == nullptr) grid.sync();
  if (threadIdx.x == 0) xb_words = make_uint4(0u, 0u, 0u, 0u);
  __syncthreads();
  const XcdBarrier xb = xcd_barrier_post((unsigned*)(p.ws + WS_BAR), (volatile LAS unsigned*)&xb_words);
  run_from<0>(p, smem, xb);
}
#else
template <int PH>
__global__ void __launch_bounds__(256, 2) phase_k(Params p) {
  __shared__ __attribute__((aligned(16))) char smem[73728];
  run_phase<PH>(p, smem);
}
template <int PH>
static void launch_from(const Params& p, int grid, hipStream_t stream) {
  hipLaunchKernelGGL(phase_k<PH>, dim3(grid), dim3(256), 0, stream, p);
  if constexpr (PH + 1 < NPHASE) launch_from<PH + 1>(p, grid, stream);
}
#endif

extern "C" void kernel_launch(void* const* d_in, const int* in_sizes, int n_in, void* d_out, int out_size, void* d_ws, size_t ws_size, hipStream_t stream) {
  static int grid_blocks = 0;
  if (!grid_blocks) {
    int dev = 0, cus = 0, per_cu = 0;
    (void)hipGetDevice(&dev);
    (void)hipDeviceGetAttribute(&cus, hipDeviceAttributeMultiprocessorCount, dev);
#if COOP
    (void)hipOccupancyMaxActiveBlocksPerMultiprocessor(&per_cu, mega, 256, 0);
#else
    per_cu = 2;
#endif
    if (per_cu < 1) per_cu = 1;
    if (per_cu > 2) per_cu = 2;
    grid_blocks = cus * per_cu;
  }
  Params p{};
  const float** pp = (const float**)&p;
  for (int i = 0; i < 33; ++i) pp[i] = (const float*)d_in[i];
  p.out = (float*)d_out;
  p.ws = (char*)d_ws;
#if COOP
  (void)hipMemsetAsync(d_ws, 0, XCD_BAR_WORDS * 4, stream);
  void* args[] = {&p};
  hipError_t e = hipLaunchCooperativeKernel((void*)mega, dim3(grid_blocks), dim3(256), args, 0, stream);
  if (e != hipSuccess) fprintf(stderr, "cooperative launch failed: %s (grid %d)\n", hipGetErrorString(e), grid_blocks);
#else
  launch_from<0>(p, grid_blocks, stream);
#endif
}
```

Measured before the change: 4.666 ms.

## Pad workspace row strides to avoid channel conflicts and stage GLA Q/KD in LDS

Adds padded leading dimensions for the activation buffer H, the transposed weights, the compressed KV, the per-head keys and the GLA decayed Q/K buffers. The intent is to break power-of-two strides that cause memory channel or cache-set conflicts in the GEMM and attention loads. In gla_main, the per-chunk Q tile, the decay vector and the KD tile are now loaded into shared memory through buffer loads rather than read straight from global memory by each MFMA. This adds workspace footprint and extra barriers, and every producer and consumer of these buffers must agree on the new strides.

```diff
diff --git a/kernel.hip b/kernel.hip
--- a/kernel.hip
+++ b/kernel.hip
@@ -22,26 +22,27 @@
 
 constexpr int D = 2048, NTOK = 12288, NCTX = 4096;
 constexpr float EPS = 1e-6f;
+constexpr int LDH = 2112, LDW = 2112, LDC = 576, LDKB = 3136, LDQ = 1088;
 constexpr size_t OUT_CKV = 25165824, OUT_KROPE = 29360128, OUT_S5 = 29884416, OUT_GLA = 30408704;
 constexpr size_t WS_BAR = 0;
 constexpr size_t WS_WT_MLA_IN = 16384;
-constexpr size_t WS_WT_MLA_UKV = WS_WT_MLA_IN + 2ull * 5760 * 2048 * 2;
-constexpr size_t WS_WT_MLA_OUT = WS_WT_MLA_UKV + 2ull * 4096 * 512 * 2;
-constexpr size_t WS_WT_S5_IN = WS_WT_MLA_OUT + 2ull * 2048 * 2048 * 2;
-constexpr size_t WS_WT_S5_GLU = WS_WT_S5_IN + 4096ull * 2048 * 2;
-constexpr size_t WS_WT_S5_OUT = WS_WT_S5_GLU + 2048ull * 2048 * 2;
-constexpr size_t WS_WT_GLA_IN = WS_WT_S5_OUT + 2048ull * 2048 * 2;
-constexpr size_t WS_WT_GLA_OUT = WS_WT_GLA_IN + 6272ull * 2048 * 2;
-constexpr size_t WS_MOD = WS_WT_GLA_OUT + 2048ull * 2048 * 2;
+constexpr size_t WS_WT_MLA_UKV = WS_WT_MLA_IN + 2ull * 5760 * LDW * 2;
+constexpr size_t WS_WT_MLA_OUT = WS_WT_MLA_UKV + 2ull * 4096 * LDC * 2;
+constexpr size_t WS_WT_S5_IN = WS_WT_MLA_OUT + 2ull * 2048 * LDW * 2;
+constexpr size_t WS_WT_S5_GLU = WS_WT_S5_IN + 4096ull * LDW * 2;
+constexpr size_t WS_WT_S5_OUT = WS_WT_S5_GLU + 2048ull * LDW * 2;
+constexpr size_t WS_WT_GLA_IN = WS_WT_S5_OUT + 2048ull * LDW * 2;
+constexpr size_t WS_WT_GLA_OUT = WS_WT_GLA_IN + 6272ull * LDW * 2;
+constexpr size_t WS_MOD = WS_WT_GLA_OUT + 2048ull * LDW * 2;
 constexpr size_t WS_H = WS_MOD + 4ull * 9 * 6144 * 4;
-constexpr size_t WS_OP = WS_H + 12288ull * 2048 * 2;
+constexpr size_t WS_OP = WS_H + 12288ull * LDH * 2;
 constexpr size_t WS_SCR = WS_OP + 12288ull * 2048 * 4;
 constexpr size_t A_QB = WS_SCR;
 constexpr size_t A_CKVRAW = A_QB + 12288ull * 3072 * 2;
 constexpr size_t A_CKVALL = A_CKVRAW + 12288ull * 512 * 4;
-constexpr size_t A_SGATE = A_CKVALL + 14336ull * 512 * 2;
+constexpr size_t A_SGATE = A_CKVALL + 14336ull * LDC * 2;
 constexpr size_t A_KB = A_SGATE + 12288ull * 2048 * 2;
-constexpr size_t A_VT = A_KB + 14336ull * 16 * 192 * 2;
+constexpr size_t A_VT = A_KB + 14336ull * LDKB * 2;
 constexpr size_t B_U = WS_SCR;
 constexpr size_t B_SGATE = B_U + 12288ull * 2048 * 4;
 constexpr size_t B_YB = B_SGATE + 12288ull * 2048 * 2;
@@ -52,8 +53,8 @@
 constexpr size_t C_SGATE = C_VT + 12288ull * 2048 * 2;
 constexpr size_t C_GLR = C_SGATE + 12288ull * 2048 * 2;
 constexpr size_t C_QT = C_GLR + 12288ull * 32 * 4;
-constexpr size_t C_KT = C_QT + 2ull * 12288 * 1024 * 2;
-constexpr size_t C_KDT = C_KT + 2ull * 12288 * 1024 * 2;
+constexpr size_t C_KT = C_QT + 2ull * 12288 * LDQ * 2;
+constexpr size_t C_KDT = C_KT + 2ull * 12288 * LDQ * 2;
 constexpr size_t C_DN = C_KDT + 2ull * 12288 * 1024 * 2;
 constexpr size_t C_OB = C_DN + 2ull * 192 * 1024 * 4;
 
@@ -136,7 +137,7 @@
   __syncthreads();
 }
 
-DI void transpose_job(const float* __restrict__ src, u16* __restrict__ dst, int K, int N, int Npad, float* tile) {
+DI void transpose_job(const float* __restrict__ src, u16* __restrict__ dst, int K, int N, int Npad, int ldw, float* tile) {
   const int tid = tid_();
   const int nkt = K / 64, total = nkt * (Npad / 64);
   for (int t = blockIdx.x; t < total; t += gridDim.x) {
@@ -151,7 +152,7 @@
     v0.z = pk2(tile[(ks + 4) * 65 + n], tile[(ks + 5) * 65 + n]); v0.w = pk2(tile[(ks + 6) * 65 + n], tile[(ks + 7) * 65 + n]);
     v1.x = pk2(tile[(ks + 8) * 65 + n], tile[(ks + 9) * 65 + n]); v1.y = pk2(tile[(ks + 10) * 65 + n], tile[(ks + 11) * 65 + n]);
     v1.z = pk2(tile[(ks + 12) * 65 + n], tile[(ks + 13) * 65 + n]); v1.w = pk2(tile[(ks + 14) * 65 + n], tile[(ks + 15) * 65 + n]);
-    u16* d = dst + (size_t)(n0 + n) * K + k0 + ks;
+    u16* d = dst + (size_t)(n0 + n) * ldw + k0 + ks;
     *(u32x4*)d = v0; *(u32x4*)(d + 8) = v1;
     __syncthreads();
   }
@@ -162,15 +163,15 @@
   float* tile = (float*)smem;
   char* ws = p.ws;
   for (int j = 0; j < 2; ++j) {
-    transpose_job(p.mla_w_in + (size_t)j * 2048 * 5696, (u16*)(ws + WS_WT_MLA_IN) + (size_t)j * 5760 * 2048, 2048, 5696, 5760, tile);
-    transpose_job(p.mla_w_ukv + (size_t)j * 512 * 4096, (u16*)(ws + WS_WT_MLA_UKV) + (size_t)j * 4096 * 512, 512, 4096, 4096, tile);
-    transpose_job(p.mla_w_out + (size_t)j * 2048 * 2048, (u16*)(ws + WS_WT_MLA_OUT) + (size_t)j * 2048 * 2048, 2048, 2048, 2048, tile);
-  }
-  transpose_job(p.s5_w_in, (u16*)(ws + WS_WT_S5_IN), 2048, 4096, 4096, tile);
-  transpose_job(p.s5_w_glu, (u16*)(ws + WS_WT_S5_GLU), 2048, 2048, 2048, tile);
-  transpose_job(p.s5_w_out, (u16*)(ws + WS_WT_S5_OUT), 2048, 2048, 2048, tile);
-  transpose_job(p.gla_w_in, (u16*)(ws + WS_WT_GLA_IN), 2048, 6176, 6272, tile);
-  transpose_job(p.gla_w_out, (u16*)(ws + WS_WT_GLA_OUT), 2048, 2048, 2048, tile);
+    transpose_job(p.mla_w_in + (size_t)j * 2048 * 5696, (u16*)(ws + WS_WT_MLA_IN) + (size_t)j * 5760 * LDW, 2048, 5696, 5760, LDW, tile);
+    transpose_job(p.mla_w_ukv + (size_t)j * 512 * 4096, (u16*)(ws + WS_WT_MLA_UKV) + (size_t)j * 4096 * LDC, 512, 4096, 4096, LDC, tile);
+    transpose_job(p.mla_w_out + (size_t)j * 2048 * 2048, (u16*)(ws + WS_WT_MLA_OUT) + (size_t)j * 2048 * LDW, 2048, 2048, 2048, LDW, tile);
+  }
+  transpose_job(p.s5_w_in, (u16*)(ws + WS_WT_S5_IN), 2048, 4096, 4096, LDW, tile);
+  transpose_job(p.s5_w_glu, (u16*)(ws + WS_WT_S5_GLU), 2048, 2048, 2048, LDW, tile);
+  transpose_job(p.s5_w_out, (u16*)(ws + WS_WT_S5_OUT), 2048, 2048, 2048, LDW, tile);
+  transpose_job(p.gla_w_in, (u16*)(ws + WS_WT_GLA_IN), 2048, 6176, 6272, LDW, tile);
+  transpose_job(p.gla_w_out, (u16*)(ws + WS_WT_GLA_OUT), 2048, 2048, 2048, LDW, tile);
 }
 
 DI void norm_phase(const Params& p, int l, bool first) {
@@ -213,7 +214,7 @@
       const float rstd = rsqrtf(ss * (1.f / D) + EPS);
       const float* npre = p.norm_pre + l * D;
       const float* sh = mod + (size_t)(l * 9 + cd) * 6144;
-      u16* hrow = H + (size_t)T * D;
+      u16* hrow = H + (size_t)T * LDH;
 #pragma unroll
       for (int j = 0; j < 8; ++j) {
         const int col = (j * 64 + lane) * 4;
@@ -320,7 +321,7 @@
 DI void mla_g1(const Params& p, int j, char* smem) {
   char* ws = p.ws;
   const u16* H = (const u16*)(ws + WS_H);
-  const u16* Wt = (const u16*)(ws + WS_WT_MLA_IN) + (size_t)j * 5760 * 2048;
+  const u16* Wt = (const u16*)(ws + WS_WT_MLA_IN) + (size_t)j * 5760 * LDW;
   auto epi = [&](int tm, int tn, const f32x16& acc, int r, int h) {
     char* ws2 = p.ws;
     u16* QB = (u16*)(ws2 + A_QB); float* CKVRAW = (float*)(ws2 + A_CKVRAW); u16* SG = (u16*)(ws2 + A_SGATE); u16* KB = (u16*)(ws2 + A_KB);
@@ -347,14 +348,14 @@
       const size_t R = kvrow_of(m);
       for (int hd = 0; hd < 16; ++hd)
 #pragma unroll
-        for (int g = 0; g < 4; ++g) st_bf4(KB + (R * 16 + hd) * 192 + 128 + c0 + 8 * g + 4 * h, v[4 * g], v[4 * g + 1], v[4 * g + 2], v[4 * g + 3]);
+        for (int g = 0; g < 4; ++g) st_bf4(KB + R * LDKB + hd * 192 + 128 + c0 + 8 * g + 4 * h, v[4 * g], v[4 * g + 1], v[4 * g + 2], v[4 * g + 3]);
     } else if (tn < 5696) {
 #pragma unroll
       for (int g = 0; g < 4; ++g) st_bf4(SG + (size_t)m * 2048 + (tn - 3648) + 8 * g + 4 * h, siluf(acc[4 * g]), siluf(acc[4 * g + 1]), siluf(acc[4 * g + 2]), siluf(acc[4 * g + 3]));
     }
   };
   const int wv_ = __builtin_amdgcn_readfirstlane(tid_() >> 6);
-  for_tiles(48, 45, [&](int mt, int nt) { gemm_tile<true>(wv_, H, 2048, Wt, 2048, 2048, mt * 256, nt * 128, epi, smem); });
+  for_tiles(48, 45, [&](int mt, int nt) { gemm_tile<true>(wv_, H, LDH, Wt, LDW, 2048, mt * 256, nt * 128, epi, smem); });
 }
 
 DI void mla_a2(const Params& p, int j) {
@@ -367,7 +368,7 @@
     int T = -1, cb = 0, ct = 0;
     if (R < NCTX) T = R;
     else { const int r2 = R - NCTX; cb = r2 / 1280; const int tp = r2 - cb * 1280; if (tp < 1024) T = NCTX + cb * 1024 + tp; else ct = tp - 1024; }
-    u16* dst = CKVALL + (size_t)R * 512;
+    u16* dst = CKVALL + (size_t)R * LDC;
     if (T >= 0) {
       const float* src = CKVRAW + (size_t)T * 512;
       const f32x4 a = *(const f32x4*)(src + lane * 4), b = *(const f32x4*)(src + 256 + lane * 4);
@@ -389,7 +390,7 @@
       st_bf4(dst + 256 + lane * 4, b[0], b[1], b[2], b[3]);
       const float kr = p.cache_krope[((size_t)(cb * 2 + j) * 256 + ct) * 64 + lane];
       const u16 kb = f2bf(kr);
-      for (int hd = 0; hd < 16; ++hd) KB[((size_t)R * 16 + hd) * 192 + 128 + lane] = kb;
+      for (int hd = 0; hd < 16; ++hd) KB[(size_t)R * LDKB + hd * 192 + 128 + lane] = kb;
     }
   }
 }
@@ -397,12 +398,12 @@
 DI void mla_g2(const Params& p, int j, char* smem) {
   char* ws = p.ws;
   const u16* CKVALL = (const u16*)(ws + A_CKVALL);
-  const u16* Wt = (const u16*)(ws + WS_WT_MLA_UKV) + (size_t)j * 4096 * 512;
+  const u16* Wt = (const u16*)(ws + WS_WT_MLA_UKV) + (size_t)j * 4096 * LDC;
   u16* KB = (u16*)(ws + A_KB); u16* VT = (u16*)(ws + A_VT);
   auto epiK = [&](int tm, int tn, const f32x16& acc, int r, int h) {
     const size_t R = tm + r; const int hd = tn >> 8, wi = tn & 255;
 #pragma unroll
-    for (int g = 0; g < 4; ++g) st_bf4(KB + (R * 16 + hd) * 192 + wi + 8 * g + 4 * h, acc[4 * g], acc[4 * g + 1], acc[4 * g + 2], acc[4 * g + 3]);
+    for (int g = 0; g < 4; ++g) st_bf4(KB + R * LDKB + hd * 192 + wi + 8 * g + 4 * h, acc[4 * g], acc[4 * g + 1], acc[4 * g + 2], acc[4 * g + 3]);
   };
   auto epiV = [&](int tm, int tn, const f32x16& acc, int r, int h) {
     const int n = tn + r; const int hd = n >> 8, d = (n & 255) - 128;
@@ -415,8 +416,8 @@
   };
   const int wv_ = __builtin_amdgcn_readfirstlane(tid_() >> 6);
   for_tiles(56, 32, [&](int mt, int nt) {
-    if ((nt & 1) == 0) gemm_tile<true>(wv_, CKVALL, 512, Wt, 512, 512, mt * 256, nt * 128, epiK, smem);
-    else gemm_tile<false>(wv_, CKVALL, 512, Wt, 512, 512, mt * 256, nt * 128, epiV, smem);
+    if ((nt & 1) == 0) gemm_tile<true>(wv_, CKVALL, LDC, Wt, LDC, 512, mt * 256, nt * 128, epiK, smem);
+    else gemm_tile<false>(wv_, CKVALL, LDC, Wt, LDC, 512, mt * 256, nt * 128, epiV, smem);
   });
 }
 
@@ -444,14 +445,14 @@
 #pragma unroll
       for (int e = 0; e < 16; ++e) O[dt][e] = 0.f;
     float mrun = -INFINITY, lrun = 0.f;
-    const u16* kg = KB + ((size_t)R0 * 16 + head) * 192;
+    const u16* kg = KB + (size_t)R0 * LDKB + head * 192;
     const u16* vg = VT + vbase + (size_t)(head * 128) * nkeys;
     u32x4 rk[6], rv[4];
     const __amdgpu_buffer_rsrc_t Krs = __builtin_amdgcn_make_buffer_rsrc((void*)kg, 0, 0x7fffffff, 0x00020000);
     const __amdgpu_buffer_rsrc_t Vrs = __builtin_amdgcn_make_buffer_rsrc((void*)vg, 0, 0x7fffffff, 0x00020000);
-    const int kvo = (tid >> 2) * 6144 + (tid & 3) * 16;
+    const int kvo = (tid >> 2) * (LDKB * 2) + (tid & 3) * 16;
     const int vvo = (tid >> 3) * nkeys * 2 + (tid & 7) * 16;
-#define AT_LOAD(KT0) { _Pragma("unroll") for (int i = 0; i < 6; ++i) rk[i] = __builtin_bit_cast(u32x4, __builtin_amdgcn_raw_buffer_load_b128(Krs, kvo + 64 * i, (KT0) * 6144, 0)); \
+#define AT_LOAD(KT0) { _Pragma("unroll") for (int i = 0; i < 6; ++i) rk[i] = __builtin_bit_cast(u32x4, __builtin_amdgcn_raw_buffer_load_b128(Krs, kvo + 64 * i, (KT0) * (LDKB * 2), 0)); \
                        _Pragma("unroll") for (int i = 0; i < 4; ++i) rv[i] = __builtin_bit_cast(u32x4, __builtin_amdgcn_raw_buffer_load_b128(Vrs, vvo, (32 * i * nkeys + (KT0)) * 2, 0)); }
 #define AT_STORE() { _Pragma("unroll") for (int i = 0; i < 6; ++i) *(u32x4*)(Ks + (tid >> 2) * 400 + ((tid & 3) + 4 * i) * 16) = rk[i]; \
                      _Pragma("unroll") for (int i = 0; i < 4; ++i) { const int sg = tid & 7; char* d = Vs + ((tid >> 3) + 32 * i) * 144 + (sg >> 1) * 32 + (sg & 1) * 8; \
@@ -507,8 +508,9 @@
 #pragma unroll
       for (int g = 0; g < 4; ++g) {
         const size_t o = (size_t)(T0 + r) * 2048 + head * 128 + dt * 32 + 8 * g + 4 * h;
+        const size_t oo = (size_t)(T0 + r) * LDH + head * 128 + dt * 32 + 8 * g + 4 * h;
         const u32x2 sg = *(const u32x2*)(SG + o);
-        st_bf4(OG + o, O[dt][4 * g] * inv * bflo(sg.x), O[dt][4 * g + 1] * inv * bfhi(sg.x), O[dt][4 * g + 2] * inv * bflo(sg.y), O[dt][4 * g + 3] * inv * bfhi(sg.y));
+        st_bf4(OG + oo, O[dt][4 * g] * inv * bflo(sg.x), O[dt][4 * g + 1] * inv * bfhi(sg.x), O[dt][4 * g + 2] * inv * bflo(sg.y), O[dt][4 * g + 3] * inv * bfhi(sg.y));
       }
   }
 }
@@ -521,7 +523,7 @@
     for (int g = 0; g < 4; ++g) st_bf4(OP + m * 2048 + tn + 8 * g + 4 * h, acc[4 * g], acc[4 * g + 1], acc[4 * g + 2], acc[4 * g + 3]);
   };
   const int wv_ = __builtin_amdgcn_readfirstlane(tid_() >> 6);
-  for_tiles(48, 16, [&](int mt, int nt) { gemm_tile<true>(wv_, A, 2048, Wt, 2048, 2048, mt * 256, nt * 128, epi, smem); });
+  for_tiles(48, 16, [&](int mt, int nt) { gemm_tile<true>(wv_, A, LDH, Wt, LDW, 2048, mt * 256, nt * 128, epi, smem); });
 }
 
 DI void s5_g1(const Params& p, char* smem) {
@@ -539,7 +541,7 @@
     }
   };
   const int wv_ = __builtin_amdgcn_readfirstlane(tid_() >> 6);
-  for_tiles(48, 32, [&](int mt, int nt) { gemm_tile<true>(wv_, H, 2048, Wt, 2048, 2048, mt * 256, nt * 128, epi, smem); });
+  for_tiles(48, 32, [&](int mt, int nt) { gemm_tile<true>(wv_, H, LDH, Wt, LDW, 2048, mt * 256, nt * 128, epi, smem); });
 }
 
 DI void s5_scan(const Params& p, char* smem) {
@@ -653,7 +655,7 @@
     const int col = (int)((i * 4) & 2047);
     const f32x4 u = ld_bf4(U + i * 4), a = ld_bf4(YF + i * 4), b = ld_bf4(YB + i * 4), d = *(const f32x4*)(p.s5_d + col);
     const f32x4 y = d * u + a + b;
-    st_bf4(YG + i * 4, gelu_tanh(y[0]), gelu_tanh(y[1]), gelu_tanh(y[2]), gelu_tanh(y[3]));
+    st_bf4(YG + ((i * 4) >> 11) * LDH + col, gelu_tanh(y[0]), gelu_tanh(y[1]), gelu_tanh(y[2]), gelu_tanh(y[3]));
   }
 }
 
@@ -667,13 +669,13 @@
     for (int g = 0; g < 4; ++g) {
       const int n = tn + 8 * g + 4 * h;
       const f32x4 bg = *(const f32x4*)(p.s5_b_glu + n);
-      const u32x2 yv = *(const u32x2*)(YG + m * 2048 + n), sg = *(const u32x2*)(SG + m * 2048 + n);
-      st_bf4(Z + m * 2048 + n, bflo(yv.x) * sigmf(acc[4 * g] + bg[0]) * bflo(sg.x), bfhi(yv.x) * sigmf(acc[4 * g + 1] + bg[1]) * bfhi(sg.x),
+      const u32x2 yv = *(const u32x2*)(YG + m * LDH + n), sg = *(const u32x2*)(SG + m * 2048 + n);
+      st_bf4(Z + m * LDH + n, bflo(yv.x) * sigmf(acc[4 * g] + bg[0]) * bflo(sg.x), bfhi(yv.x) * sigmf(acc[4 * g + 1] + bg[1]) * bfhi(sg.x),
              bflo(yv.y) * sigmf(acc[4 * g + 2] + bg[2]) * bflo(sg.y), bfhi(yv.y) * sigmf(acc[4 * g + 3] + bg[3]) * bfhi(sg.y));
     }
   };
   const int wv_ = __builtin_amdgcn_readfirstlane(tid_() >> 6);
-  for_tiles(48, 16, [&](int mt, int nt) { gemm_tile<true>(wv_, YG, 2048, Wt, 2048, 2048, mt * 256, nt * 128, epi, smem); });
+  for_tiles(48, 16, [&](int mt, int nt) { gemm_tile<true>(wv_, YG, LDH, Wt, LDW, 2048, mt * 256, nt * 128, epi, smem); });
 }
 
 DI void gla_g1(const Params& p, char* smem) {
@@ -706,8 +708,8 @@
   };
   const int wv_ = __builtin_amdgcn_readfirstlane(tid_() >> 6);
   for_tiles(48, 49, [&](int mt, int nt) {
-    if (nt >= 16 && nt < 32) gemm_tile<false>(wv_, H, 2048, Wt, 2048, 2048, mt * 256, nt * 128, epiV, smem);
-    else gemm_tile<true>(wv_, H, 2048, Wt, 2048, 2048, mt * 256, nt * 128, epi, smem);
+    if (nt >= 16 && nt < 32) gemm_tile<false>(wv_, H, LDH, Wt, LDW, 2048, mt * 256, nt * 128, epiV, smem);
+    else gemm_tile<true>(wv_, H, LDH, Wt, LDW, 2048, mt * 256, nt * 128, epi, smem);
   });
 }
 
@@ -750,8 +752,8 @@
         run += logsigf(z) * 0.0625f;
         const size_t T = (size_t)c * 64 + i;
         const float q_ = bf2f(QG[T * 1024 + ch]), k_ = bf2f(KG[T * 1024 + ch]);
-        QT[((size_t)dir * NTOK + T) * 1024 + ch] = f2bf(q_ * __expf(run));
-        KT[((size_t)dir * NTOK + T) * 1024 + ch] = f2bf(k_ * __expf(-run));
+        QT[((size_t)dir * NTOK + T) * LDQ + ch] = f2bf(q_ * __expf(run));
+        KT[((size_t)dir * NTOK + T) * LDQ + ch] = f2bf(k_ * __expf(-run));
         kdv[e] = k_ * __expf(tot - run);
       }
       u32x4 pk;
@@ -769,8 +771,11 @@
   const u16* QT = (const u16*)(ws + C_QT); const u16* KT = (const u16*)(ws + C_KT); const u16* KDT = (const u16*)(ws + C_KDT); const u16* VT = (const u16*)(ws + C_VT);
   const float* DN = (const float*)(ws + C_DN);
   u16* OF = (u16*)(ws + WS_OP); u16* OB = (u16*)(ws + C_OB);
-  u16* att = (u16*)smem;
-  const int lane = tid_() & 63, w = tid_() >> 6, r = lane & 31, h = lane >> 5;
+  char* buf = smem;
+  u16* att = (u16*)(smem + 36864);
+  float* dns = (float*)(smem + 36864 + 9216);
+  const int tid = tid_();
+  const int lane = tid & 63, w = tid >> 6, r = lane & 31, h = lane >> 5;
   for (int it = blockIdx.x; it < 768; it += gridDim.x) {
     const bool lat = it < 256;
     const int i2 = lat ? it : it - 256;
@@ -794,19 +799,30 @@
     for (int cc = 0; cc < nc; ++cc) {
       const int c = dir ? nc - 1 - cc : cc;
       const int Tc = T0 + c * 64, cgx = Tc >> 6;
-      const u16* qt = QT + ((size_t)dir * NTOK + Tc) * 1024 + hd * 256;
-      const u16* kt = KT + ((size_t)dir * NTOK + Tc) * 1024 + hd * 256;
+      const u16* kt = KT + ((size_t)dir * NTOK + Tc) * LDQ + hd * 256;
       const u16* kdT = KDT + ((size_t)((dir * 192 + cgx) * 4 + hd) * 256) * 64;
       const u16* vT = VT + ((size_t)cgx * 2048 + vcol0 + r) * 64;
-      const float* dn = DN + (size_t)(dir * 192 + cgx) * 1024 + hd * 256;
+      {
+        u32x4 rq[8];
+        const u16* qt = QT + ((size_t)dir * NTOK + Tc) * LDQ + hd * 256;
+        const __amdgpu_buffer_rsrc_t qrs = __builtin_amdgcn_make_buffer_rsrc((void*)qt, 0, 0x7fffffff, 0x00020000);
+#pragma unroll
+        for (int i = 0; i < 8; ++i) rq[i] = __builtin_bit_cast(u32x4, __builtin_amdgcn_raw_buffer_load_b128(qrs, (tid >> 5) * (LDQ * 2) + (tid & 31) * 16, i * 8 * (LDQ * 2), 0));
+        const float dnv = DN[(size_t)(dir * 192 + cgx) * 1024 + hd * 256 + tid];
+        __syncthreads();
+#pragma unroll
+        for (int i = 0; i < 8; ++i) *(u32x4*)(buf + ((tid >> 5) + 8 * i) * 528 + (tid & 31) * 16) = rq[i];
+        dns[tid] = dnv;
+        __syncthreads();
+      }
       {
         f32x16 a;
 #pragma unroll
         for (int e = 0; e < 16; ++e) a[e] = 0.f;
         const int ci = w >> 1, si = w & 1;
-        const u16* qa = qt + (size_t)(32 * ci + r) * 1024 + 8 * h; const u16* kb = kt + (size_t)(32 * si + r) * 1024 + 8 * h;
-#pragma unroll
-        for (int ks = 0; ks < 16; ++ks) a = MFMA32(*(const bf16x8*)(qa + ks * 16), *(const bf16x8*)(kb + ks * 16), a);
+        const char* qa = buf + (32 * ci + r) * 528 + h * 16; const u16* kb = kt + (size_t)(32 * si + r) * LDQ + 8 * h;
+#pragma unroll
+        for (int ks = 0; ks < 16; ++ks) a = MFMA32(*(const bf16x8*)(qa + ks * 32), *(const bf16x8*)(kb + ks * 16), a);
 #pragma unroll
         for (int e = 0; e < 16; ++e) {
           const int cr_ = 32 * ci + crow(e, h), sc_ = 32 * si + r;
@@ -814,7 +830,6 @@
           att[cr_ * 72 + sc_] = keep ? f2bf(a[e]) : (u16)0;
         }
       }
-      __syncthreads();
       f32x16 o[2];
 #pragma unroll
       for (int q = 0; q < 2; ++q)
@@ -827,11 +842,21 @@
           const bf16x8 sf = pack8(S[mt], s);
 #pragma unroll
           for (int q = 0; q < 2; ++q) {
-            const u16* qa = qt + (size_t)(32 * q + r) * 1024 + 32 * mt + 16 * s + 4 * h;
-            const s16x4 lo = *(const s16x4*)qa, hi = *(const s16x4*)(qa + 8);
+            const char* qa = buf + (32 * q + r) * 528 + (32 * mt + 16 * s + 4 * h) * 2;
+            const s16x4 lo = *(const s16x4*)qa, hi = *(const s16x4*)(qa + 16);
             o[q] = MFMA32(cat4(lo, hi), sf, o[q]);
           }
         }
+      {
+        u32x4 rq[8];
+        const __amdgpu_buffer_rsrc_t krs = __builtin_amdgcn_make_buffer_rsrc((void*)kdT, 0, 0x7fffffff, 0x00020000);
+#pragma unroll
+        for (int i = 0; i < 8; ++i) rq[i] = __builtin_bit_cast(u32x4, __builtin_amdgcn_raw_buffer_load_b128(krs, tid * 16, i * 4096, 0));
+        __syncthreads();
+#pragma unroll
+        for (int i = 0; i < 8; ++i) *(u32x4*)(buf + ((tid >> 3) + 32 * i) * 144 + (tid & 7) * 16) = rq[i];
+        __syncthreads();
+      }
       bf16x8 vf[4];
 #pragma unroll
       for (int ks = 0; ks < 4; ++ks) vf[ks] = *(const bf16x8*)(vT + ks * 16 + 8 * h);
@@ -847,14 +872,13 @@
       for (int mt = 0; mt < 8; ++mt) {
 #pragma unroll
         for (int g = 0; g < 4; ++g) {
-          const f32x4 d4 = *(const f32x4*)(dn + 32 * mt + 8 * g + 4 * h);
+          const f32x4 d4 = *(const f32x4*)(dns + 32 * mt + 8 * g + 4 * h);
 #pragma unroll
           for (int e = 0; e < 4; ++e) S[mt][4 * g + e] *= d4[e];
         }
 #pragma unroll
-        for (int ks = 0; ks < 4; ++ks) { const bf16x8 af = *(const bf16x8*)(kdT + (size_t)(32 * mt + r) * 64 + ks * 16 + 8 * h); S[mt] = MFMA32(af, vf[ks], S[mt]); }
-      }
-      __syncthreads();
+        for (int ks = 0; ks < 4; ++ks) { const bf16x8 af = *(const bf16x8*)(buf + (32 * mt + r) * 144 + ks * 32 + h * 16); S[mt] = MFMA32(af, vf[ks], S[mt]); }
+      }
     }
     if (!lat) {
       float* so = p.out + OUT_GLA + ((size_t)((bs * 2 + dir) * 4 + hd) * 256) * 512 + (sl * 128 + w * 32 + r);
@@ -864,6 +888,7 @@
         for (int e = 0; e < 16; ++e) so[(size_t)(32 * mt + crow(e, h)) * 512] = S[mt][e];
     }
   }
+  __syncthreads();
 }
 
 DI void gla_norm(const Params& p) {
@@ -889,7 +914,7 @@
       const f32x4 ng = *(const f32x4*)(p.gla_norm + (col & 511));
       const u32x2 sg = *(const u32x2*)(SG + o);
       const f32x4 y = x[j] * ss[j >> 1] * ng;
-      st_bf4(OG + o, y[0] * bflo(sg.x), y[1] * bfhi(sg.x), y[2] * bflo(sg.y), y[3] * bfhi(sg.y));
+      st_bf4(OG + (size_t)T * LDH + col, y[0] * bflo(sg.x), y[1] * bfhi(sg.x), y[2] * bflo(sg.y), y[3] * bfhi(sg.y));
     }
   }
 }
@@ -987,7 +1012,7 @@
   else if constexpr (PH == 21) mla_a2(p, 1);
   else if constexpr (PH == 22) mla_g2(p, 1, smem);
   else if constexpr (PH == 23) mla_attn(p, smem);
-  else if constexpr (PH == 24) gemm_out(p, (const u16*)(ws + WS_H), (const u16*)(ws + WS_WT_MLA_OUT) + (size_t)2048 * 2048, smem);
+  else if constexpr (PH == 24) gemm_out(p, (const u16*)(ws + WS_H), (const u16*)(ws + WS_WT_MLA_OUT) + (size_t)2048 * LDW, smem);
   else if constexpr (PH == 25) norm_phase(p, 4, false);
 }
 
```

After: 4.390 ms. 1.06x faster.
